# Kernel tuning notes

Measured on AMD Instinct MI355X. Metric: run time of the kernel, lower is better.

The kernel has to match this reference:

```python
"""Two-layer hybrid decoder trunk with adaLN conditioning.

Layer 0 (even): one combined input projection feeds two parallel head groups:
  A = short gated convolution  y_a = Bg * conv3(Cg * xa)   (8 channel groups x 128)
  B = chunked causal spatial-gating MLP  y_b = u * (tril(W_s) norm(v) + b)  (8 head groups x 128, chunks of 128)
  each branch is multiplied by its own SiLU gate path, then concatenated -> one output projection.
Layer 1 (odd): stick-breaking attention (16 heads x 64, QK-norm, no positional encoding,
  strictly causal), multiplied by a SiLU gate path -> output projection.
Every layer: x += gate(c) * mixer(RMSNorm(x) * (1 + scale(c)) + shift(c)).

Inputs:  x (BATCH, SEQ, D_MODEL) f32, c (BATCH, D_MODEL) f32, plus weights.
Output:  (BATCH, SEQ, D_MODEL).
"""
import jax, jax.numpy as jnp
from jax import lax

D_MODEL = 1024
BATCH = 2
SEQ = 8192
DEPTH = 2

D_A = D_MODEL
CONV_W = 3
D_B = D_MODEL
DH_B = 128
G_B = D_B // DH_B
CHUNK = 128
D_C = D_MODEL
DH_C = 64
H_C = D_C // DH_C
QBLK = 128

IN_AB = 4 * D_A + 3 * D_B
IN_C = 4 * D_C
N_EVEN = (DEPTH + 1) // 2
N_ODD = DEPTH // 2
EPS = 1e-6


def rms_norm(x, g):
    xf = x.astype(jnp.float32)
    y = xf * lax.rsqrt(jnp.mean(xf * xf, axis=-1, keepdims=True) + EPS)
    return (y * g.astype(jnp.float32)).astype(x.dtype)


def conv_sgmlp_mixer(h, w_in, conv_w, sg_norm, sg_w, sg_b, w_out):
    """Parallel head groups A (short gated conv) and B (chunked spatial gating)."""
    bsz, s, _ = h.shape
    proj = h @ w_in
    cuts = [D_A, 2 * D_A, 3 * D_A, 4 * D_A, 4 * D_A + D_B, 4 * D_A + 2 * D_B]
    a_b, a_c, a_x, a_z, b_u, b_v, b_z = jnp.split(proj, cuts, axis=-1)
    conv = lax.conv_general_dilated(
        a_c * a_x, conv_w[:, None, :].astype(h.dtype), window_strides=(1,),
        padding=[(CONV_W - 1, 0)], dimension_numbers=('NWC', 'WIO', 'NWC'),
        feature_group_count=D_A)
    y_a = a_b * conv * jax.nn.silu(a_z)
    nc = s // CHUNK
    v = rms_norm(b_v.reshape(bsz, nc, CHUNK, G_B, DH_B), sg_norm)
    mask = jnp.tril(jnp.ones((CHUNK, CHUNK), dtype=bool))
    w_s = jnp.where(mask[None], sg_w, 0.0)
    sgate = jnp.einsum('gts,bcsgd->bctgd', w_s, v) + sg_b.T[:, :, None]
    y_b = b_u * sgate.reshape(bsz, s, D_B) * jax.nn.silu(b_z)
    return jnp.concatenate([y_a, y_b], axis=-1) @ w_out


def stick_breaking_attention(q, k, v):
    """q, k, v: (B, S, H, dh). A[t,s] = beta_ts * prod_{s<j<t}(1 - beta_tj), s < t."""
    bsz, s, h, dh = q.shape
    nb = s // QBLK
    qf = q.astype(jnp.float32) * (dh ** -0.5)
    kf = k.astype(jnp.float32)
    vf = v.astype(jnp.float32)
    q_blocks = qf.reshape(bsz, nb, QBLK, h, dh).transpose(1, 0, 2, 3, 4)
    key_pos = jnp.arange(s)

    def block(args):
        qb, i = args
        qpos = i * QBLK + jnp.arange(QBLK)
        z = jnp.einsum('bthd,bshd->bhts', qb, kf)
        causal = key_pos[None, :] < qpos[:, None]
        log_beta = jax.nn.log_sigmoid(z)
        log_1mb = jnp.where(causal, log_beta - z, 0.0)
        suffix = lax.cumsum(log_1mb, axis=3, reverse=True) - log_1mb
        w = jnp.where(causal, jnp.exp(log_beta + suffix), 0.0)
        return jnp.einsum('bhts,bshd->bthd', w, vf)

    out = lax.map(block, (q_blocks, jnp.arange(nb)))
    return out.transpose(1, 0, 2, 3, 4).reshape(bsz, s, h, dh).astype(q.dtype)


def stick_breaking_mixer(h, w_in, q_norm, k_norm, w_out):
    bsz, s, _ = h.shape
    q, k, v, z = jnp.split(h @ w_in, 4, axis=-1)
    q = rms_norm(q.reshape(bsz, s, H_C, DH_C), q_norm)
    k = rms_norm(k.reshape(bsz, s, H_C, DH_C), k_norm)
    v = v.reshape(bsz, s, H_C, DH_C)
    o = stick_breaking_attention(q, k, v).reshape(bsz, s, D_C)
    return (o * jax.nn.silu(z)) @ w_out


def setup_inputs(seed: int = 0) -> dict:
    key = jax.random.key(seed)
    ks = jax.random.split(key, 16)

    def nrm(k, shape, scale):
        return jax.random.normal(k, shape, jnp.float32) * scale

    return {
        "x": nrm(ks[0], (BATCH, SEQ, D_MODEL), 1.0),
        "c": nrm(ks[1], (BATCH, D_MODEL), 1.0),
        "ln_g": 1.0 + nrm(ks[2], (DEPTH, D_MODEL), 0.1),
        "ada_w": nrm(ks[3], (DEPTH, D_MODEL, 3 * D_MODEL), D_MODEL ** -0.5),
        "ada_b": nrm(ks[4], (DEPTH, 3 * D_MODEL), 0.1),
        "w_in_ab": nrm(ks[5], (N_EVEN, D_MODEL, IN_AB), D_MODEL ** -0.5),
        "conv_w": nrm(ks[6], (N_EVEN, CONV_W, D_A), CONV_W ** -0.5),
        "sg_norm": 1.0 + nrm(ks[7], (N_EVEN, G_B, DH_B), 0.1),
        "sg_w": nrm(ks[8], (N_EVEN, G_B, CHUNK, CHUNK), CHUNK ** -0.5),
        "sg_b": 1.0 + nrm(ks[9], (N_EVEN, G_B, CHUNK), 0.1),
        "w_out_ab": nrm(ks[10], (N_EVEN, D_A + D_B, D_MODEL), (D_A + D_B) ** -0.5),
        "w_in_c": nrm(ks[11], (N_ODD, D_MODEL, IN_C), D_MODEL ** -0.5),
        "q_norm": 1.0 + nrm(ks[12], (N_ODD, DH_C), 0.1),
        "k_norm": 1.0 + nrm(ks[13], (N_ODD, DH_C), 0.1),
        "w_out_c": nrm(ks[14], (N_ODD, D_C, D_MODEL), D_C ** -0.5),
    }


def reference(x, c, ln_g, ada_w, ada_b, w_in_ab, conv_w, sg_norm, sg_w, sg_b,
              w_out_ab, w_in_c, q_norm, k_norm, w_out_c):
    c_act = jax.nn.silu(c)
    for l in range(DEPTH):
        mod = c_act @ ada_w[l] + ada_b[l]
        shift, scale, gate = jnp.split(mod, 3, axis=-1)
        h = rms_norm(x, ln_g[l]) * (1.0 + scale[:, None, :]) + shift[:, None, :]
        i = l // 2
        if l % 2 == 0:
            out = conv_sgmlp_mixer(h, w_in_ab[i], conv_w[i], sg_norm[i], sg_w[i],
                                   sg_b[i], w_out_ab[i])
        else:
            out = stick_breaking_mixer(h, w_in_c[i], q_norm[i], k_norm[i], w_out_c[i])
        x = x + gate[:, None, :] * out
    return x
```

## Files before the change

### kernel.hip

```cpp
#include <hip/hip_runtime.h>
#include <hip/hip_cooperative_groups.h>
#include <cstdio>
#include <cstdint>
namespace cg = cooperative_groups;

#ifndef MK_MULTI
#define MK_MULTI 0
#endif

#define LAS __attribute__((address_space(3)))
typedef unsigned short bf16_t;
typedef short bf16x8 __attribute__((ext_vector_type(8)));
typedef float f32x4 __attribute__((ext_vector_type(4)));
typedef float f32x16 __attribute__((ext_vector_type(16)));
typedef unsigned u32x4 __attribute__((ext_vector_type(4)));
typedef unsigned u32x2 __attribute__((ext_vector_type(2)));

constexpr int BATCH = 2, SEQ = 8192, D = 1024, M = BATCH * SEQ;
constexpr int IN_AB = 7168, IN_C = 4096;
constexpr float EPS = 1e-6f;
constexpr int NWAVES = 8, NTHR = 512;
constexpr float LOG2E = 1.4426950408889634f;

constexpr size_t MiB = 1u << 20;
constexpr size_t WS_CTL = 0, CTL_ZERO_BYTES = 64 * 1024;
constexpr size_t WS_MOD = 1 * MiB;
constexpr size_t WS_WAB = 2 * MiB;
constexpr size_t WS_WOAB = 16 * MiB;
constexpr size_t WS_WC = 20 * MiB;
constexpr size_t WS_WOC = 28 * MiB;
constexpr size_t WS_U = 32 * MiB, WS_G = 64 * MiB, WS_UZ = 96 * MiB, WS_V = 128 * MiB;
constexpr size_t WS_H0 = 160 * MiB;
constexpr size_t WS_Y = 160 * MiB;
constexpr size_t WS_X1 = 32 * MiB;
constexpr size_t WS_H1 = 96 * MiB;
constexpr size_t WS_Q = 128 * MiB, WS_K = 160 * MiB, WS_Z = 192 * MiB, WS_VT = 224 * MiB;
constexpr size_t WS_OZ = 96 * MiB;
constexpr size_t WS_END = 256 * MiB;
static_assert(WS_G - WS_U == (size_t)M * D * 2 && WS_UZ - WS_G == (size_t)M * D * 2 && WS_V - WS_UZ == (size_t)M * D * 2 && WS_K - WS_Q == (size_t)M * D * 2 && WS_Z - WS_K == (size_t)M * D * 2, "contiguous activations");

constexpr int LDS_BYTES = 147456;

typedef float f32x2_t __attribute__((ext_vector_type(2))); typedef __bf16 bf16x2_t __attribute__((ext_vector_type(2)));
__device__ __forceinline__ unsigned cvt_pk_bf16(float lo, float hi) { f32x2_t v = {lo, hi}; bf16x2_t b = __builtin_convertvector(v, bf16x2_t); return __builtin_bit_cast(unsigned, b); }
__device__ __forceinline__ float bf_lo(unsigned u) { return __uint_as_float(u << 16); }
__device__ __forceinline__ float bf_hi(unsigned u) { return __uint_as_float(u & 0xffff0000u); }
__device__ __forceinline__ float fast_exp2(float x) { return __builtin_amdgcn_exp2f(x); }
__device__ __forceinline__ float fast_log2(float x) { return __builtin_amdgcn_logf(x); }
__device__ __forceinline__ float fast_rcp(float x) { return __builtin_amdgcn_rcpf(x); }
__device__ __forceinline__ float silu_f(float v) { return v * fast_rcp(1.0f + fast_exp2(-LOG2E * v)); }

namespace pg8 {
constexpr int BM = 256, BK = 64, HALF = 128, HTB = HALF * BK * 2, STAGE_BYTES = 8 * HTB, NXCD = 8, WGM = 8;
__host__ __device__ __forceinline__ int lds_byte(int r, int c) { const int st = (r >> 4) * 2 + (c >> 5), rr = r & 15, cc = c & 31, ob = rr * 64 + cc * 2; return st * 1024 + (ob ^ (((ob >> 9) & 1) << 5)); }
__host__ __device__ __forceinline__ void stage_rc(int b, int& R, int& C) { const int st = b / 1024, sb = b % 1024, swz = sb ^ (((sb >> 9) & 1) << 5); R = (st >> 1) * 16 + swz / 64; C = (st & 1) * 32 + (swz % 64) / 2; }
__host__ __device__ __forceinline__ int perm32(int rho) { const int n = rho >> 4, i = rho & 15; return 8 * (i >> 2) + 4 * n + (i & 3); }

struct Unit { int pm, pn, sel; };
struct Sched2 {
    const bf16_t *A0, *B0, *A1, *B1; int nM0, nN0, nwg0, nM1, nN1, nwg1, G, c, K;
    __device__ void init(const bf16_t* a0, const bf16_t* b0, int m0, int n0, const bf16_t* a1, const bf16_t* b1, int m1, int n1, int K_, int G_, int c_) {
        A0 = a0; B0 = b0; nM0 = m0 / BM; nN0 = n0 / BM; nwg0 = nM0 * nN0; A1 = a1; B1 = b1; nM1 = m1 / BM; nN1 = n1 / BM; nwg1 = nM1 * nN1; K = K_; G = G_; c = c_; }
    __device__ static void map(int wgid, int nM, int nN, int& pm, int& pn) {
        const int nwg = nM * nN; { const int q = nwg / NXCD, r = nwg % NXCD, xcd = wgid % NXCD, off = wgid / NXCD; wgid = (xcd < r ? xcd * (q + 1) : r * (q + 1) + (xcd - r) * q) + off; }
        const int nig = WGM * nN, gid = wgid / nig, fm = gid * WGM, gsz = (nM - fm) < WGM ? (nM - fm) : WGM;
        pm = fm + ((wgid % nig) % gsz); pn = (wgid % nig) / gsz; }
    __device__ bool next(int i, Unit& u) const {
        const int L = i * G + c;
        if (L < nwg0) { map(L, nM0, nN0, u.pm, u.pn); u.sel = 0; return true; }
        if (L < nwg0 + nwg1) { map(L - nwg0, nM1, nN1, u.pm, u.pn); u.sel = 1; return true; }
        return false; }
    __device__ __forceinline__ const char* baseA(const Unit& u) const { return (const char*)(u.sel ? A1 : A0) + (size_t)u.pm * BM * K * 2; }
    __device__ __forceinline__ const char* baseB(const Unit& u) const { return (const char*)(u.sel ? B1 : B0) + (size_t)u.pn * BM * K * 2; }
};

template <class Epi, bool ALIGN_EPI, bool SP2>
__device__ __forceinline__ void gemm_phase(LAS unsigned char* lds, const Sched2& S, const Epi& E) {
    const int tid = threadIdx.x, wid = __builtin_amdgcn_readfirstlane(tid >> 6), lane = tid & 63, wr = wid >> 2, wc = wid & 3, fr = lane & 15, fq = lane >> 4;
    const int K = S.K, nt = K / BK;
    unsigned voffA[2], voffB[2];
#pragma unroll
    for (int i = 0; i < 2; ++i) { int R, C; stage_rc(tid * 16 + i * 8192, R, C); const int Rb = Epi::PERM ? ((R & ~31) + perm32(R & 31)) : R;
        voffA[i] = (unsigned)(R * K + C) * 2u; voffB[i] = (unsigned)(Rb * K + C) * 2u; }
    const size_t kstep = (size_t)(BK * 2);
    const size_t hstep = (size_t)HALF * K * 2;
    const unsigned ldsw = (unsigned)wid * 1024u;
    const int aoff = lds_byte(wr * 64 + fr, fq * 8), boff = lds_byte(wc * 32 + fr, fq * 8);
#define PG8_SA(b, h) (((b) * 2 + (h)) * HTB)
#define PG8_SB(b, h) ((4 + (b) * 2 + (h)) * HTB)
#define PG8_STAGE(bufoff, gbase, voff) do { _Pragma("unroll") for (int _i = 0; _i < 2; ++_i) \
        __builtin_amdgcn_global_load_lds((const unsigned*)((const char*)(gbase) + (voff)[_i]), (LAS unsigned*)(lds + (bufoff) + ldsw + _i * 8192), 16, 0, 0); } while (0)
#define PG8_LDA(dst, b, h) do { _Pragma("unroll") for (int m = 0; m < 4; ++m) _Pragma("unroll") for (int k = 0; k < 2; ++k) dst[m][k] = *(const LAS bf16x8*)(lds + PG8_SA(b, h) + aoff + m * 2048 + k * 1024); } while (0)
#define PG8_LDB(dst, b, h) do { _Pragma("unroll") for (int n = 0; n < 2; ++n) _Pragma("unroll") for (int k = 0; k < 2; ++k) dst[n][k] = *(const LAS bf16x8*)(lds + PG8_SB(b, h) + boff + n * 2048 + k * 1024); } while (0)
#define PG8_MMA(ai, bj, At, Bt) do { __builtin_amdgcn_s_setprio(1); _Pragma("unroll") for (int m = 0; m < 4; ++m) _Pragma("unroll") for (int n = 0; n < 2; ++n) _Pragma("unroll") for (int k = 0; k < 2; ++k) \
        acc[ai][bj][m][n] = __builtin_amdgcn_mfma_f32_16x16x32_bf16(Bt[n][k], At[m][k], acc[ai][bj][m][n], 0, 0, 0); __builtin_amdgcn_s_setprio(0); } while (0)
#define PG8_WAIT_V(n) asm volatile("s_waitcnt vmcnt(" #n ")" ::: "memory")
#define PG8_WAIT_L(n) asm volatile("s_waitcnt lgkmcnt(" #n ")" ::: "memory")
#define PG8_BAR __builtin_amdgcn_s_barrier()
#define PG8_SCHED __builtin_amdgcn_sched_barrier(0)
    Unit cur, nxt; int ui = 0;
    if (!S.next(0, cur)) return;
    f32x4 acc[2][2][4][2];
#pragma unroll
    for (int a = 0; a < 2; ++a)
#pragma unroll
        for (int b = 0; b < 2; ++b)
#pragma unroll
            for (int m = 0; m < 4; ++m)
#pragma unroll
                for (int n = 0; n < 2; ++n) acc[a][b][m][n] = (f32x4){0.f, 0.f, 0.f, 0.f};
    bf16x8 At[4][2], B0[2][2], B1[2][2];
    const char* cA = S.baseA(cur); const char* cB = S.baseB(cur);
    if constexpr (SP2) {
        PG8_STAGE(PG8_SB(0, 0), cB, voffB); PG8_STAGE(PG8_SB(0, 1), cB + hstep, voffB); PG8_STAGE(PG8_SA(0, 0), cA, voffA); PG8_STAGE(PG8_SA(0, 1), cA + hstep, voffA);
        if (wr == 1) PG8_BAR;
        PG8_WAIT_V(2); PG8_BAR;
        PG8_STAGE(PG8_SB(1, 0), cB + kstep, voffB); PG8_STAGE(PG8_SA(1, 0), cA + kstep, voffA); PG8_STAGE(PG8_SB(1, 1), cB + hstep + kstep, voffB);
        PG8_WAIT_V(6); PG8_BAR;
    } else {
        PG8_STAGE(PG8_SB(0, 0), cB, voffB); PG8_STAGE(PG8_SA(0, 0), cA, voffA); PG8_STAGE(PG8_SB(0, 1), cB + hstep, voffB); PG8_STAGE(PG8_SA(0, 1), cA + hstep, voffA);
        if (wr == 1) PG8_BAR;
        PG8_WAIT_V(4); PG8_BAR;
        PG8_STAGE(PG8_SB(1, 0), cB + kstep, voffB); PG8_STAGE(PG8_SA(1, 0), cA + kstep, voffA); PG8_STAGE(PG8_SB(1, 1), cB + hstep + kstep, voffB);
        PG8_WAIT_V(6); PG8_BAR;
    }
    for (;;) {
        const bool has_next = S.next(ui + 1, nxt);
        const char* nA = has_next ? S.baseA(nxt) : cA; const char* nB = has_next ? S.baseB(nxt) : cB;
        for (int t = 0; t < nt; t += 2) {
            const bool last = (t == nt - 2);
            const char* a1 = cA + (size_t)(t + 1) * kstep;
            const char* a2 = last ? nA : cA + (size_t)(t + 2) * kstep; const char* b2 = last ? nB : cB + (size_t)(t + 2) * kstep;
            const char* a3 = a2 + kstep; const char* b3 = b2 + kstep;
            if constexpr (SP2) {
            PG8_LDB(B0, 0, 0); PG8_LDB(B1, 0, 1); PG8_SCHED; PG8_LDA(At, 0, 0); PG8_STAGE(PG8_SA(1, 1), a1 + hstep, voffA);
            PG8_WAIT_V(8); PG8_WAIT_L(0); PG8_BAR; PG8_MMA(0, 0, At, B0); PG8_MMA(0, 1, At, B1); PG8_BAR; PG8_SCHED;
            PG8_LDA(At, 0, 1); PG8_STAGE(PG8_SB(0, 0), b2, voffB); PG8_STAGE(PG8_SB(0, 1), b2 + hstep, voffB); PG8_STAGE(PG8_SA(0, 0), a2, voffA);
            PG8_WAIT_V(8); PG8_WAIT_L(0); PG8_BAR; PG8_MMA(1, 0, At, B0); PG8_MMA(1, 1, At, B1); PG8_BAR; PG8_SCHED;
            PG8_LDB(B0, 1, 0); PG8_LDB(B1, 1, 1); PG8_SCHED; PG8_LDA(At, 1, 0); PG8_STAGE(PG8_SA(0, 1), a2 + hstep, voffA);
            PG8_WAIT_V(8); PG8_WAIT_L(0); PG8_BAR; PG8_MMA(0, 0, At, B0); PG8_MMA(0, 1, At, B1); PG8_BAR; PG8_SCHED;
            PG8_LDA(At, 1, 1); PG8_STAGE(PG8_SB(1, 0), b3, voffB); PG8_STAGE(PG8_SB(1, 1), b3 + hstep, voffB); PG8_STAGE(PG8_SA(1, 0), a3, voffA);
            PG8_WAIT_V(8); PG8_WAIT_L(0); PG8_BAR; PG8_MMA(1, 0, At, B0); PG8_MMA(1, 1, At, B1); PG8_BAR; PG8_SCHED;
            } else {
            PG8_LDB(B0, 0, 0); PG8_SCHED; PG8_LDA(At, 0, 0); PG8_STAGE(PG8_SA(1, 1), a1 + hstep, voffA);
            PG8_WAIT_L(8); PG8_BAR; PG8_WAIT_L(0); PG8_MMA(0, 0, At, B0); PG8_BAR; PG8_SCHED;
            PG8_LDB(B1, 0, 1); PG8_STAGE(PG8_SB(0, 0), b2, voffB);
            PG8_BAR; PG8_WAIT_L(0); PG8_MMA(0, 1, At, B1); PG8_BAR;
            PG8_LDA(At, 0, 1); PG8_STAGE(PG8_SA(0, 0), a2, voffA);
            PG8_BAR; PG8_WAIT_L(0); PG8_MMA(1, 0, At, B0); PG8_BAR; PG8_SCHED;
            PG8_STAGE(PG8_SB(0, 1), b2 + hstep, voffB);
            PG8_WAIT_V(6); PG8_BAR; PG8_MMA(1, 1, At, B1); PG8_BAR;
            PG8_LDB(B0, 1, 0); PG8_SCHED; PG8_LDA(At, 1, 0); PG8_STAGE(PG8_SA(0, 1), a2 + hstep, voffA);
            PG8_WAIT_L(8); PG8_BAR; PG8_WAIT_L(0); PG8_MMA(0, 0, At, B0); PG8_BAR; PG8_SCHED;
            PG8_LDB(B1, 1, 1); PG8_STAGE(PG8_SB(1, 0), b3, voffB);
            PG8_BAR; PG8_WAIT_L(0); PG8_MMA(0, 1, At, B1); PG8_BAR;
            PG8_LDA(At, 1, 1); PG8_STAGE(PG8_SA(1, 0), a3, voffA);
            PG8_BAR; PG8_WAIT_L(0); PG8_MMA(1, 0, At, B0); PG8_BAR; PG8_SCHED;
            PG8_STAGE(PG8_SB(1, 1), b3 + hstep, voffB);
            PG8_WAIT_V(6); PG8_BAR; PG8_MMA(1, 1, At, B1); PG8_BAR;
            }
        }
        if constexpr (ALIGN_EPI) { if (wr == 0) PG8_BAR; }
        E(acc, cur, wr, wc, fr, fq);
        if (!has_next) break;
#pragma unroll
        for (int a = 0; a < 2; ++a)
#pragma unroll
            for (int b = 0; b < 2; ++b)
#pragma unroll
                for (int m = 0; m < 4; ++m)
#pragma unroll
                    for (int n = 0; n < 2; ++n) acc[a][b][m][n] = (f32x4){0.f, 0.f, 0.f, 0.f};
        cur = nxt; cA = nA; cB = nB; ++ui;
        if constexpr (ALIGN_EPI) { if (wr == 1) PG8_BAR; }
    }
    PG8_WAIT_V(0);
    if constexpr (!ALIGN_EPI) { if (wr == 0) PG8_BAR; }
    PG8_BAR;
#undef PG8_SA
#undef PG8_SB
#undef PG8_STAGE
#undef PG8_LDA
#undef PG8_LDB
#undef PG8_MMA
#undef PG8_WAIT_V
#undef PG8_WAIT_L
#undef PG8_BAR
#undef PG8_SCHED
}

struct EpiP1 {
    static constexpr bool PERM = true;
    bf16_t* U;
    __device__ __forceinline__ void operator()(const f32x4 (&acc)[2][2][4][2], const Unit& u, int wr, int wc, int fr, int fq) const {
        const int row0 = u.pm * BM + wr * 64 + fr;
        bf16_t* O = U + (size_t)(u.pn >> 3) * ((size_t)M * D);
        if (u.pn < 24) {
            const bool act = u.pn >= 8;
            const int col0 = (u.pn & 7) * 128 + wc * 32 + 8 * fq;
#pragma unroll
            for (int ai = 0; ai < 2; ++ai)
#pragma unroll
                for (int m = 0; m < 4; ++m) { bf16_t* rowp = O + (size_t)(row0 + ai * HALF + m * 16) * D + col0;
                    f32x4 a0 = acc[ai][0][m][0], a1 = acc[ai][0][m][1], b0 = acc[ai][1][m][0], b1 = acc[ai][1][m][1];
                    if (act) {
#pragma unroll
                        for (int j = 0; j < 4; ++j) { b0[j] = silu_f(b0[j]); b1[j] = silu_f(b1[j]); } }
                    a0 = a0 * b0; a1 = a1 * b1;
                    u32x4 w; w.x = cvt_pk_bf16(a0[0], a0[1]); w.y = cvt_pk_bf16(a0[2], a0[3]); w.z = cvt_pk_bf16(a1[0], a1[1]); w.w = cvt_pk_bf16(a1[2], a1[3]);
                    *(u32x4*)rowp = w; }
        } else {
            const int col0 = (u.pn - 24) * 256 + wc * 32 + 8 * fq;
#pragma unroll
            for (int ai = 0; ai < 2; ++ai)
#pragma unroll
                for (int m = 0; m < 4; ++m) { bf16_t* rowp = O + (size_t)(row0 + ai * HALF + m * 16) * D + col0;
#pragma unroll
                    for (int bj = 0; bj < 2; ++bj) { const f32x4 v0 = acc[ai][bj][m][0], v1 = acc[ai][bj][m][1];
                        u32x4 w; w.x = cvt_pk_bf16(v0[0], v0[1]); w.y = cvt_pk_bf16(v0[2], v0[3]); w.z = cvt_pk_bf16(v1[0], v1[1]); w.w = cvt_pk_bf16(v1[2], v1[3]);
                        *(u32x4*)(rowp + bj * HALF) = w; } }
        }
    }
};
struct EpiP5 {
    static constexpr bool PERM = true;
    bf16_t *Q, *VT; const float *qn, *kn;
    __device__ __forceinline__ void operator()(const f32x4 (&acc)[2][2][4][2], const Unit& u, int wr, int wc, int fr, int fq) const {
        const int row0 = u.pm * BM + wr * 64 + fr;
        if (u.sel == 1) {
            const int col0 = u.pn * BM + wc * 32 + 8 * fq;
#pragma unroll
            for (int ai = 0; ai < 2; ++ai)
#pragma unroll
                for (int m = 0; m < 4; ++m) { bf16_t* rowp = VT + (size_t)(row0 + ai * HALF + m * 16) * M + col0;
#pragma unroll
                    for (int bj = 0; bj < 2; ++bj) { const f32x4 v0 = acc[ai][bj][m][0], v1 = acc[ai][bj][m][1];
                        u32x4 w; w.x = cvt_pk_bf16(v0[0], v0[1]); w.y = cvt_pk_bf16(v0[2], v0[3]); w.z = cvt_pk_bf16(v1[0], v1[1]); w.w = cvt_pk_bf16(v1[2], v1[3]);
                        *(u32x4*)(rowp + bj * HALF) = w; } }
        } else if (u.pn >= 8) {
            const int col0 = (u.pn - 8) * BM + wc * 32 + 8 * fq;
#pragma unroll
            for (int ai = 0; ai < 2; ++ai)
#pragma unroll
                for (int m = 0; m < 4; ++m) { bf16_t* rowp = Q + 2 * (size_t)M * D + (size_t)(row0 + ai * HALF + m * 16) * D + col0;
#pragma unroll
                    for (int bj = 0; bj < 2; ++bj) { f32x4 v0 = acc[ai][bj][m][0], v1 = acc[ai][bj][m][1];
#pragma unroll
                        for (int j = 0; j < 4; ++j) { v0[j] = silu_f(v0[j]); v1[j] = silu_f(v1[j]); }
                        u32x4 w; w.x = cvt_pk_bf16(v0[0], v0[1]); w.y = cvt_pk_bf16(v0[2], v0[3]); w.z = cvt_pk_bf16(v1[0], v1[1]); w.w = cvt_pk_bf16(v1[2], v1[3]);
                        *(u32x4*)(rowp + bj * HALF) = w; } }
        } else {
            const bool isq = u.pn < 4; bf16_t* O = Q + (size_t)(u.pn >> 2) * ((size_t)M * D); const float* nw = qn; if (!isq) nw = kn; const float sc = isq ? (LOG2E * 0.125f) : 1.0f;
            const int col0 = (u.pn & 3) * BM + 64 * wc + 8 * fq;
            f32x4 w4[2][2];
#pragma unroll
            for (int bj = 0; bj < 2; ++bj)
#pragma unroll
                for (int n = 0; n < 2; ++n) w4[bj][n] = *(const f32x4*)(nw + 32 * bj + 8 * fq + 4 * n);
#pragma unroll
            for (int ai = 0; ai < 2; ++ai)
#pragma unroll
                for (int m = 0; m < 4; ++m) {
                    float ss = 0.f;
#pragma unroll
                    for (int bj = 0; bj < 2; ++bj)
#pragma unroll
                        for (int n = 0; n < 2; ++n) { const f32x4 v = acc[ai][bj][m][n]; ss += (v[0] * v[0] + v[1] * v[1]) + (v[2] * v[2] + v[3] * v[3]); }
                    ss += __shfl_xor(ss, 16); ss += __shfl_xor(ss, 32);
                    const float rs = __builtin_amdgcn_rsqf(ss * (1.0f / 64.0f) + EPS) * sc;
                    bf16_t* rowp = O + (size_t)(row0 + ai * HALF + m * 16) * D + col0;
#pragma unroll
                    for (int bj = 0; bj < 2; ++bj) { const f32x4 v0 = acc[ai][bj][m][0] * rs * w4[bj][0], v1 = acc[ai][bj][m][1] * rs * w4[bj][1];
                        u32x4 w; w.x = cvt_pk_bf16(v0[0], v0[1]); w.y = cvt_pk_bf16(v0[2], v0[3]); w.z = cvt_pk_bf16(v1[0], v1[1]); w.w = cvt_pk_bf16(v1[2], v1[3]);
                        *(u32x4*)(rowp + 32 * bj) = w; } }
        }
    }
};
struct EpiRes {
    static constexpr bool PERM = false;
    const float* base; float* out; const float* gate;
    __device__ __forceinline__ void operator()(const f32x4 (&acc)[2][2][4][2], const Unit& u, int wr, int wc, int fr, int fq) const {
        const int row0 = u.pm * BM + wr * 64 + fr, col0 = u.pn * BM + wc * 32 + 4 * fq;
        const float* gp = gate + ((u.pm * BM) / SEQ) * 3072 + col0;
        f32x4 gv[2][2];
#pragma unroll
        for (int bj = 0; bj < 2; ++bj)
#pragma unroll
            for (int n = 0; n < 2; ++n) gv[bj][n] = *(const f32x4*)(gp + bj * HALF + n * 16);
#pragma unroll
        for (int ai = 0; ai < 2; ++ai)
#pragma unroll
            for (int m = 0; m < 4; ++m) { const size_t off = (size_t)(row0 + ai * HALF + m * 16) * D + col0;
#pragma unroll
                for (int bj = 0; bj < 2; ++bj)
#pragma unroll
                    for (int n = 0; n < 2; ++n) { const f32x4 bs = *(const f32x4*)(base + off + bj * HALF + n * 16);
                        *(f32x4*)(out + off + bj * HALF + n * 16) = bs + gv[bj][n] * acc[ai][bj][m][n]; } }
    }
};
}

#define XB_TMO      128
#define XB_XCNT(j)  (256  + 64 * (j))
#define XB_XSUB(j)  (1280 + 64 * (j))
#define XB_XGEN(j)  (2304 + 64 * (j))
#define XB_TOP      3328
#define XB_TOPGEN   3392
#define XCD_BAR_WORDS 3456
#define XB_SPIN_CAP (1u << 18)
__device__ __forceinline__ unsigned xb_ld(unsigned* p)              { return __hip_atomic_load(p, __ATOMIC_RELAXED, __HIP_MEMORY_SCOPE_AGENT); }
__device__ __forceinline__ unsigned xb_add(unsigned* p, unsigned v) { return __hip_atomic_fetch_add(p, v, __ATOMIC_RELAXED, __HIP_MEMORY_SCOPE_AGENT); }
__device__ __forceinline__ unsigned xb_xcc_id() { return (unsigned)__builtin_amdgcn_s_getreg((3 << 11) | 20) & 0xFu; }
#define XB_SPIN(cond, bar) do { unsigned _sp = 0; while (cond) { __builtin_amdgcn_s_sleep(1); \
    if ((++_sp & 255u) == 0u) { if (xb_ld(&(bar)[XB_TMO])) break; if (_sp > XB_SPIN_CAP) { atomicAdd(&(bar)[XB_TMO], 1u); break; } } } } while (0)
struct XcdBarrier { unsigned* bar; unsigned x; volatile LAS unsigned* st; };
__device__ __forceinline__ XcdBarrier xcd_barrier_post(unsigned* bar, volatile LAS unsigned* st) {
    XcdBarrier b; b.bar = bar; b.x = xb_xcc_id(); b.st = st;
    if (threadIdx.x == 0) (void)xb_add(&bar[XB_XCNT(b.x)], 1u);
    return b;
}
__device__ __forceinline__ void xcd_barrier_complete(unsigned* bar, unsigned x, unsigned& nloc, unsigned& nx) {
    const unsigned G = gridDim.x * gridDim.y * gridDim.z;
    unsigned sum, cnt, mine, sp = 0u;
    for (;;) {
        sum = 0u; cnt = 0u; mine = 0u;
#pragma unroll
        for (unsigned j = 0; j < 16; ++j) { const unsigned c = xb_ld(&bar[XB_XCNT(j)]); sum += c; cnt += (c > 0u) ? 1u : 0u; mine = (j == x) ? c : mine; }
        if (sum == G) break;
        __builtin_amdgcn_s_sleep(1);
        if ((++sp & 255u) == 0u) { if (xb_ld(&bar[XB_TMO])) break; if (sp > XB_SPIN_CAP) { atomicAdd(&bar[XB_TMO], 1u); break; } }
    }
    nloc = mine > 0u ? mine : 1u; nx = cnt > 0u ? cnt : 1u;
}
__device__ __forceinline__ void xcd_barrier(const XcdBarrier& b) {
    asm volatile("s_waitcnt vmcnt(0)" ::: "memory");
    __syncthreads();
    if (threadIdx.x == 0) {
        unsigned* bar = b.bar;
        __builtin_amdgcn_s_waitcnt(0);
        unsigned nloc = b.st[0], nx = b.st[1];
        if (nloc == 0u) { xcd_barrier_complete(bar, b.x, nloc, nx); b.st[0] = nloc; b.st[1] = nx; }
        const unsigned old = xb_add(&bar[XB_XSUB(b.x)], 1u);
        const unsigned gen = old / nloc;
        if (old + 1u == (gen + 1u) * nloc) {
            __builtin_amdgcn_fence(__ATOMIC_RELEASE, "agent");
            asm volatile("s_waitcnt vmcnt(0)" ::: "memory");
            const unsigned og = xb_add(&bar[XB_TOP], 1u);
            const unsigned tg = og / nx;
            if (og + 1u == (tg + 1u) * nx) xb_add(&bar[XB_TOPGEN], 1u);
            else XB_SPIN(xb_ld(&bar[XB_TOPGEN]) == tg, bar);
            __builtin_amdgcn_fence(__ATOMIC_ACQUIRE, "agent");
            xb_add(&bar[XB_XGEN(b.x)], 1u);
            asm volatile("s_waitcnt vmcnt(0)" ::: "memory");
        } else {
            XB_SPIN(xb_ld(&bar[XB_XGEN(b.x)]) == gen, bar);
            __builtin_amdgcn_fence(__ATOMIC_ACQUIRE, "agent");
            asm volatile("s_waitcnt vmcnt(0)" ::: "memory");
        }
    }
    __syncthreads();
}

struct Args {
    const float *x, *c, *ln_g, *ada_w, *ada_b, *w_in_ab, *conv_w, *sg_norm, *sg_w, *sg_b, *w_out_ab, *w_in_c, *q_norm, *k_norm, *w_out_c;
    float* out; unsigned char* ws; int ph_lo, ph_hi;
};

__device__ __forceinline__ int ab_row(int c) {
    const int seg = c >> 10, cc = c & 1023, t = cc >> 7, r = cc & 127;
    switch (seg) {
        case 1: return 256 * t + r;
        case 2: return 256 * t + 128 + r;
        case 0: return 256 * (8 + t) + r;
        case 3: return 256 * (8 + t) + 128 + r;
        case 4: return 256 * (16 + t) + r;
        case 6: return 256 * (16 + t) + 128 + r;
        default: return 256 * 24 + cc;
    }
}
__device__ __forceinline__ int c_row(int c) {
    const int seg = c >> 10, cc = c & 1023;
    if (seg == 2) return 3072 + cc;
    if (seg == 3) return 2048 + cc;
    const int tile = cc >> 8, ct = cc & 255, hh = ct >> 6, bj = (ct >> 5) & 1, i = ct & 31;
    return seg * 1024 + tile * 256 + 128 * bj + 32 * hh + i;
}
template <int MODE>
__device__ __forceinline__ void p0_transpose_item(const float* W, int K, int N, bf16_t* WT, LAS float* scr, int item, int lane) {
    const int nblk = N / 32, kb = item / nblk, nb = item % nblk, k0 = 64 * kb, n0 = 32 * nb;
    const int rb = MODE == 1 ? ab_row(n0) : (MODE == 2 ? c_row(n0) : n0);
#pragma unroll 8
    for (int i = 0; i < 32; ++i) { const int kk = 2 * i + (lane >> 5); scr[kk * 33 + (lane & 31)] = W[(size_t)(k0 + kk) * N + n0 + (lane & 31)]; }
    asm volatile("s_waitcnt lgkmcnt(0)" ::: "memory");
    const int c = lane & 7;
#pragma unroll
    for (int j = 0; j < 4; ++j) { const int n = (lane >> 3) + 8 * j; const LAS float* s = scr + (8 * c) * 33 + n;
        u32x4 o; o.x = cvt_pk_bf16(s[0 * 33], s[1 * 33]); o.y = cvt_pk_bf16(s[2 * 33], s[3 * 33]); o.z = cvt_pk_bf16(s[4 * 33], s[5 * 33]); o.w = cvt_pk_bf16(s[6 * 33], s[7 * 33]);
        *(u32x4*)(WT + (size_t)(rb + n) * K + k0 + 8 * c) = o; }
    asm volatile("s_waitcnt lgkmcnt(0)" ::: "memory");
}

__device__ __forceinline__ float wave_sum(float v) {
#pragma unroll
    for (int o = 1; o < 64; o <<= 1) v += __shfl_xor(v, o);
    return v;
}
__device__ __forceinline__ void rms_phase(const float* X, const float* g, const float* mod  , bf16_t* H, int gw, int NGW, int lane) {
    for (int b = 0; b < BATCH; ++b) {
        f32x4 mul[4], sh[4];
#pragma unroll
        for (int j = 0; j < 4; ++j) { const int col = 4 * lane + 256 * j; const f32x4 gg = *(const f32x4*)(g + col), sc = *(const f32x4*)(mod + b * 3072 + 1024 + col);
            sh[j] = *(const f32x4*)(mod + b * 3072 + col); mul[j] = gg * (sc + 1.0f); }
        for (int r = gw; r < SEQ; r += NGW) {
            const size_t m = (size_t)b * SEQ + r;
            const f32x4* xr = (const f32x4*)(X + m * D) + lane;
            f32x4 v[4]; float s = 0.f;
#pragma unroll
            for (int j = 0; j < 4; ++j) { v[j] = xr[64 * j]; s += (v[j].x * v[j].x + v[j].y * v[j].y) + (v[j].z * v[j].z + v[j].w * v[j].w); }
            const float rstd = __builtin_amdgcn_rsqf(wave_sum(s) * (1.f / D) + EPS);
            u32x2* o8 = (u32x2*)(H + m * D) + lane;
#pragma unroll
            for (int j = 0; j < 4; ++j) { const f32x4 o = v[j] * rstd * mul[j] + sh[j]; u32x2 w; w.x = cvt_pk_bf16(o.x, o.y); w.y = cvt_pk_bf16(o.z, o.w); o8[64 * j] = w; }
        }
    }
}

__device__ __forceinline__ void mixer_phase(LAS unsigned char* lds, const bf16_t* U, const bf16_t* Gt, const bf16_t* UZ, const bf16_t* V, const float* conv_w, const float* sg_norm,
                                            const float* sg_w, const float* sg_b, bf16_t* Y, int vcu, int G) {
    const int tid = threadIdx.x, lane = tid & 63, w = __builtin_amdgcn_readfirstlane(tid >> 6), fr = lane & 15, fq = lane >> 4;
    constexpr int PT = 136;
    LAS bf16_t* VNT = (LAS bf16_t*)lds;
    LAS bf16_t* WL = (LAS bf16_t*)(lds + 128 * PT * 2);
    LAS float* SG = (LAS float*)lds;
    for (int unit = vcu; unit < BATCH * 64 * 8; unit += G) {
        const int g = unit & 7, cch = (unit >> 3) & 63, b = unit >> 9; const size_t r0 = (size_t)b * SEQ + cch * 128;
        { const int c8 = tid & 15, rg = tid >> 4, ch = 128 * g + 8 * c8; const size_t row = r0 + 4 * rg;
          float cw[3][8];
#pragma unroll
          for (int k = 0; k < 3; ++k) { const f32x4 a = *(const f32x4*)(conv_w + k * D + ch), bq = *(const f32x4*)(conv_w + k * D + ch + 4);
              cw[k][0] = a.x; cw[k][1] = a.y; cw[k][2] = a.z; cw[k][3] = a.w; cw[k][4] = bq.x; cw[k][5] = bq.y; cw[k][6] = bq.z; cw[k][7] = bq.w; }
          u32x4 ur[6];
          const bool halo0 = (cch == 0 && rg == 0);
#pragma unroll
          for (int i = 0; i < 6; ++i) { if (i < 2 && halo0) ur[i] = (u32x4){0u, 0u, 0u, 0u}; else ur[i] = *(const u32x4*)(U + (row + i - 2) * D + ch); }
#pragma unroll
          for (int i = 0; i < 4; ++i) { const u32x4 gv = *(const u32x4*)(Gt + (row + i) * D + ch); float o[8];
#pragma unroll
              for (int p = 0; p < 4; ++p) { const unsigned u0 = ur[i][p], u1 = ur[i + 1][p], u2 = ur[i + 2][p];
                  o[2 * p] = bf_lo(gv[p]) * (cw[0][2 * p] * bf_lo(u0) + cw[1][2 * p] * bf_lo(u1) + cw[2][2 * p] * bf_lo(u2));
                  o[2 * p + 1] = bf_hi(gv[p]) * (cw[0][2 * p + 1] * bf_hi(u0) + cw[1][2 * p + 1] * bf_hi(u1) + cw[2][2 * p + 1] * bf_hi(u2)); }
              u32x4 wv; wv.x = cvt_pk_bf16(o[0], o[1]); wv.y = cvt_pk_bf16(o[2], o[3]); wv.z = cvt_pk_bf16(o[4], o[5]); wv.w = cvt_pk_bf16(o[6], o[7]);
              *(u32x4*)(Y + (row + i) * 2048 + ch) = wv; }
        }
        { const int s = tid >> 2, qd = tid & 3; const bf16_t* vp = V + (r0 + s) * D + 128 * g + 32 * qd;
          float v[32]; float ss = 0.f;
#pragma unroll
          for (int i = 0; i < 4; ++i) { const u32x4 t = *(const u32x4*)(vp + 8 * i);
#pragma unroll
              for (int p = 0; p < 4; ++p) { v[8 * i + 2 * p] = bf_lo(t[p]); v[8 * i + 2 * p + 1] = bf_hi(t[p]); } }
#pragma unroll
          for (int i = 0; i < 32; ++i) ss += v[i] * v[i];
          ss += __shfl_xor(ss, 1); ss += __shfl_xor(ss, 2);
          const float rs = __builtin_amdgcn_rsqf(ss * (1.0f / 128.0f) + EPS);
          const float* nw = sg_norm + g * 128 + 32 * qd;
#pragma unroll
          for (int i = 0; i < 32; i += 2) { const unsigned pk = cvt_pk_bf16(v[i] * rs * nw[i], v[i + 1] * rs * nw[i + 1]);
              VNT[(32 * qd + i) * PT + s] = (bf16_t)(pk & 0xffffu); VNT[(32 * qd + i + 1) * PT + s] = (bf16_t)(pk >> 16); }
          const int t = tid >> 2, sq = tid & 3; const float* wp = sg_w + ((size_t)g * 128 + t) * 128 + 32 * sq;
#pragma unroll
          for (int i = 0; i < 4; ++i) { f32x4 a = *(const f32x4*)(wp + 8 * i), bq = *(const f32x4*)(wp + 8 * i + 4); const int s0 = 32 * sq + 8 * i;
              float e[8] = {a.x, a.y, a.z, a.w, bq.x, bq.y, bq.z, bq.w};
#pragma unroll
              for (int p = 0; p < 8; ++p) if (s0 + p > t) e[p] = 0.f;
              u32x4 wv; wv.x = cvt_pk_bf16(e[0], e[1]); wv.y = cvt_pk_bf16(e[2], e[3]); wv.z = cvt_pk_bf16(e[4], e[5]); wv.w = cvt_pk_bf16(e[6], e[7]);
              *(LAS u32x4*)(WL + t * PT + s0) = wv; }
        }
        __syncthreads();
        f32x4 acc[8];
#pragma unroll
        for (int tt = 0; tt < 8; ++tt) acc[tt] = (f32x4){0.f, 0.f, 0.f, 0.f};
#pragma unroll
        for (int ks = 0; ks < 4; ++ks) { const bf16x8 a = *(const LAS bf16x8*)(VNT + (16 * w + fr) * PT + 32 * ks + 8 * fq);
#pragma unroll
            for (int tt = 2 * ks; tt < 8; ++tt) { const bf16x8 bw = *(const LAS bf16x8*)(WL + (16 * tt + fr) * PT + 32 * ks + 8 * fq);
                acc[tt] = __builtin_amdgcn_mfma_f32_16x16x32_bf16(a, bw, acc[tt], 0, 0, 0); } }
        __syncthreads();
#pragma unroll
        for (int tt = 0; tt < 8; ++tt) { const int t = 16 * tt + fr; const float bb = sg_b[g * 128 + t];
            *(LAS f32x4*)(SG + t * 132 + 16 * w + 4 * fq) = acc[tt] + bb; }
        __syncthreads();
        { const int rr = tid >> 2, dq = tid & 3; const bf16_t* up = UZ + (r0 + rr) * D + 128 * g + 32 * dq; bf16_t* yp = Y + (r0 + rr) * 2048 + 1024 + 128 * g + 32 * dq;
#pragma unroll
          for (int i = 0; i < 4; ++i) { const u32x4 uz = *(const u32x4*)(up + 8 * i); const f32x4 s0 = *(const LAS f32x4*)(SG + rr * 132 + 32 * dq + 8 * i), s1 = *(const LAS f32x4*)(SG + rr * 132 + 32 * dq + 8 * i + 4);
              u32x4 wv; wv.x = cvt_pk_bf16(bf_lo(uz.x) * s0.x, bf_hi(uz.x) * s0.y); wv.y = cvt_pk_bf16(bf_lo(uz.y) * s0.z, bf_hi(uz.y) * s0.w);
              wv.z = cvt_pk_bf16(bf_lo(uz.z) * s1.x, bf_hi(uz.z) * s1.y); wv.w = cvt_pk_bf16(bf_lo(uz.w) * s1.z, bf_hi(uz.w) * s1.w);
              *(u32x4*)(yp + 8 * i) = wv; }
        }
        __syncthreads();
    }
}

__device__ __forceinline__ int crow(int i, int hi) { return (i & 3) + 8 * (i >> 2) + 4 * hi; }
__device__ __forceinline__ void attn_load_k(bf16x8 (&kf)[4], bool in_lds, LAS unsigned char* KL, int kl0, const bf16_t* kg, int ql, int hi) {
    if (in_lds) { const int r = kl0 + ql; LAS unsigned char* rp = KL + r * 128; const int sw = (r >> 1) & 7;
#pragma unroll
        for (int kk = 0; kk < 4; ++kk) kf[kk] = *(const LAS bf16x8*)(rp + (((2 * kk + hi) ^ sw) << 4));
    } else {
#pragma unroll
        for (int kk = 0; kk < 4; ++kk) kf[kk] = *(const bf16x8*)(kg + 16 * kk);
    }
}
__device__ __forceinline__ void attn_phase(LAS unsigned char* lds, const bf16_t* Q, const bf16_t* Kb, const bf16_t* VT, const bf16_t* Zs, bf16_t* OZ, int vcu, int G) {
    const int tid = threadIdx.x, lane = tid & 63, w = __builtin_amdgcn_readfirstlane(tid >> 6), ql = lane & 31, hi = lane >> 5;
    constexpr float STOP = 5.421010862427522e-20f;
    LAS unsigned char* KL = lds;
    LAS unsigned char* VL = lds + 65536;
    for (int unit = vcu; unit < BATCH * 16 * (SEQ / 256); unit += G) {
        const int qblk = unit & 31, h = (unit >> 5) & 15, b = unit >> 9;
        const size_t rowbase = (size_t)b * SEQ; const int q0b = 256 * qblk, kw0 = q0b >= 256 ? q0b - 256 : 0, nk = q0b + 256 - kw0;
#pragma unroll
        for (int i = 0; i < 8; ++i) { const int idx = tid + NTHR * i, r = idx >> 3, c = idx & 7;
            if (r < nk) { const u32x4 v = *(const u32x4*)(Kb + (rowbase + kw0 + r) * D + h * 64 + 8 * c); *(LAS u32x4*)(KL + r * 128 + ((c ^ ((r >> 1) & 7)) << 4)) = v; } }
#pragma unroll
        for (int i = 0; i < 8; ++i) { const int idx = tid + NTHR * i, d = idx >> 6, ch = idx & 63;
            if (8 * ch < nk) { u32x4 v = *(const u32x4*)(VT + (size_t)(h * 64 + d) * M + rowbase + kw0 + 8 * ch); const int gp = (2 * ch) ^ (d & 31);
                if (d & 1) { const u32x4 t = v; v.x = t.z; v.y = t.w; v.z = t.x; v.w = t.y; }
                *(LAS u32x4*)(VL + d * 1024 + ((gp & ~1) << 3)) = v; } }
        __syncthreads();
        const int qb = 8 * qblk + w, q0 = 32 * qb;
        bf16x8 qf[4];
        { const bf16_t* qp = Q + (rowbase + q0 + ql) * D + h * 64 + 8 * hi;
#pragma unroll
          for (int kk = 0; kk < 4; ++kk) qf[kk] = *(const bf16x8*)(qp + 16 * kk); }
        f32x16 o0, o1;
#pragma unroll
        for (int i = 0; i < 16; ++i) { o0[i] = 0.f; o1[i] = 0.f; }
        float carry = 1.f;
        bf16x8 kf[4];
        attn_load_k(kf, true, KL, q0 - kw0, nullptr, ql, hi);
        for (int kt = qb; kt >= 0; --kt) {
            const int key0 = 32 * kt; const bool in_lds = key0 >= kw0;
            u32x2 vf[2][2][2];
            if (in_lds) { const int g0 = ((key0 - kw0) >> 2) + hi;
#pragma unroll
                for (int dh = 0; dh < 2; ++dh) { LAS unsigned char* rp = VL + (32 * dh + ql) * 1024;
#pragma unroll
                    for (int s = 0; s < 2; ++s) { vf[dh][s][0] = *(const LAS u32x2*)(rp + (((g0 + 4 * s) ^ ql) << 3)); vf[dh][s][1] = *(const LAS u32x2*)(rp + (((g0 + 4 * s + 2) ^ ql) << 3)); } }
            } else { const bf16_t* vp = VT + (size_t)(h * 64 + ql) * M + rowbase + key0 + 4 * hi;
#pragma unroll
                for (int dh = 0; dh < 2; ++dh)
#pragma unroll
                    for (int s = 0; s < 2; ++s) { vf[dh][s][0] = *(const u32x2*)(vp + (size_t)dh * 32 * M + 16 * s); vf[dh][s][1] = *(const u32x2*)(vp + (size_t)dh * 32 * M + 16 * s + 8); } }
            bf16x8 kn[4];
            { const int kt2 = kt > 0 ? kt - 1 : 0; attn_load_k(kn, 32 * kt2 >= kw0, KL, 32 * kt2 - kw0, Kb + (rowbase + 32 * kt2 + ql) * D + h * 64 + 8 * hi, ql, hi); }
            f32x16 S;
#pragma unroll
            for (int i = 0; i < 16; ++i) S[i] = 0.f;
#pragma unroll
            for (int kk = 0; kk < 4; ++kk) S = __builtin_amdgcn_mfma_f32_32x32x16_bf16(kf[kk], qf[kk], S, 0, 0, 0);
            float be[16], om[16];
            const bool diag = (kt == qb);
#pragma unroll
            for (int i = 0; i < 16; ++i) { const float zc = __builtin_fmaxf(S[i], -126.0f); const float E = fast_exp2(-zc); float bv = fast_rcp(1.0f + E); float ov = E * bv;
                if (diag) { const bool valid = crow(i, hi) < ql; bv = valid ? bv : 0.f; ov = valid ? ov : 1.f; }
                be[i] = bv; om[i] = ov; }
            float gs[4], pg[4];
#pragma unroll
            for (int gi = 0; gi < 4; ++gi) { gs[gi] = (om[4 * gi] * om[4 * gi + 1]) * (om[4 * gi + 2] * om[4 * gi + 3]); pg[gi] = __shfl_xor(gs[gi], 32); }
            float run = carry; float wv[16];
#pragma unroll
            for (int gi = 3; gi >= 0; --gi) { const float base = hi == 0 ? run * pg[gi] : run;
                const float s3 = base, s2 = s3 * om[4 * gi + 3], s1 = s2 * om[4 * gi + 2], s0 = s1 * om[4 * gi + 1];
                wv[4 * gi + 3] = be[4 * gi + 3] * s3; wv[4 * gi + 2] = be[4 * gi + 2] * s2; wv[4 * gi + 1] = be[4 * gi + 1] * s1; wv[4 * gi] = be[4 * gi] * s0;
                run *= gs[gi] * pg[gi]; }
            carry = run;
#pragma unroll
            for (int s = 0; s < 2; ++s) { u32x4 pk; pk.x = cvt_pk_bf16(wv[8 * s], wv[8 * s + 1]); pk.y = cvt_pk_bf16(wv[8 * s + 2], wv[8 * s + 3]); pk.z = cvt_pk_bf16(wv[8 * s + 4], wv[8 * s + 5]); pk.w = cvt_pk_bf16(wv[8 * s + 6], wv[8 * s + 7]);
                const bf16x8 pf = __builtin_bit_cast(bf16x8, pk);
                { u32x4 a; a.x = vf[0][s][0].x; a.y = vf[0][s][0].y; a.z = vf[0][s][1].x; a.w = vf[0][s][1].y; o0 = __builtin_amdgcn_mfma_f32_32x32x16_bf16(__builtin_bit_cast(bf16x8, a), pf, o0, 0, 0, 0); }
                { u32x4 a; a.x = vf[1][s][0].x; a.y = vf[1][s][0].y; a.z = vf[1][s][1].x; a.w = vf[1][s][1].y; o1 = __builtin_amdgcn_mfma_f32_32x32x16_bf16(__builtin_bit_cast(bf16x8, a), pf, o1, 0, 0, 0); } }
#pragma unroll
            for (int kk = 0; kk < 4; ++kk) kf[kk] = kn[kk];
            if (__all(carry < STOP)) break;
        }
        const bf16_t* zp = Zs + (rowbase + q0 + ql) * D + h * 64 + 4 * hi; bf16_t* op = OZ + (rowbase + q0 + ql) * D + h * 64 + 4 * hi;
#pragma unroll
        for (int g4 = 0; g4 < 4; ++g4) {
            { const u32x2 zz = *(const u32x2*)(zp + 8 * g4); u32x2 wo; wo.x = cvt_pk_bf16(o0[4 * g4] * bf_lo(zz.x), o0[4 * g4 + 1] * bf_hi(zz.x)); wo.y = cvt_pk_bf16(o0[4 * g4 + 2] * bf_lo(zz.y), o0[4 * g4 + 3] * bf_hi(zz.y)); *(u32x2*)(op + 8 * g4) = wo; }
            { const u32x2 zz = *(const u32x2*)(zp + 32 + 8 * g4); u32x2 wo; wo.x = cvt_pk_bf16(o1[4 * g4] * bf_lo(zz.x), o1[4 * g4 + 1] * bf_hi(zz.x)); wo.y = cvt_pk_bf16(o1[4 * g4 + 2] * bf_lo(zz.y), o1[4 * g4 + 3] * bf_hi(zz.y)); *(u32x2*)(op + 32 + 8 * g4) = wo; }
        }
        __syncthreads();
    }
}

constexpr int N_PHASES = 9;
__global__ void __launch_bounds__(NTHR, 2) hybrid_fwd(Args a) {
    extern __shared__ __attribute__((aligned(16))) unsigned char lds_raw[];
    LAS unsigned char* lds = (LAS unsigned char*)lds_raw;
    const int tid = threadIdx.x, lane = tid & 63, wave = __builtin_amdgcn_readfirstlane(tid >> 6);
    const int G = gridDim.x, bx = blockIdx.x;
    const int vcu = (G % 8 == 0) ? (bx % 8) * (G / 8) + bx / 8 : bx;
    const int gw = vcu * NWAVES + wave, NGW = G * NWAVES;
    unsigned char* ws = a.ws;
    float* MOD = (float*)(ws + WS_MOD);
    bf16_t* WAB = (bf16_t*)(ws + WS_WAB); bf16_t* WOAB = (bf16_t*)(ws + WS_WOAB); bf16_t* WC = (bf16_t*)(ws + WS_WC); bf16_t* WOC = (bf16_t*)(ws + WS_WOC);
    bf16_t* H0 = (bf16_t*)(ws + WS_H0); bf16_t* Y = (bf16_t*)(ws + WS_Y);
    bf16_t* Ub = (bf16_t*)(ws + WS_U); bf16_t* Gb = (bf16_t*)(ws + WS_G); bf16_t* UZb = (bf16_t*)(ws + WS_UZ); bf16_t* Vb = (bf16_t*)(ws + WS_V);
    float* X1 = (float*)(ws + WS_X1); bf16_t* H1 = (bf16_t*)(ws + WS_H1);
    bf16_t* Qb = (bf16_t*)(ws + WS_Q); bf16_t* Kb = (bf16_t*)(ws + WS_K); bf16_t* Zb = (bf16_t*)(ws + WS_Z); bf16_t* VTb = (bf16_t*)(ws + WS_VT); bf16_t* OZb = (bf16_t*)(ws + WS_OZ);
    const int lo = a.ph_lo, hi = a.ph_hi;
#define IN(k) (lo <= (k) && (k) < hi)
    volatile LAS unsigned* bst = (volatile LAS unsigned*)(lds + 131072 + 320);
    if (tid < 4) bst[tid] = 0u;
    __syncthreads();
    XcdBarrier xbar; xbar.bar = (unsigned*)(ws + WS_CTL); xbar.x = 0; xbar.st = bst;
    if (hi - lo > 1) xbar = xcd_barrier_post((unsigned*)(ws + WS_CTL), bst);
#define SEAM(k) do { if (IN(k) && IN((k) + 1)) xcd_barrier(xbar); } while (0)

    if (IN(0)) {
        for (int task = bx; task < 192; task += G) {
            LAS float* sc_l = (LAS float*)lds; LAS float* red = sc_l + 2048;
            for (int i = tid; i < BATCH * D; i += NTHR) { const float v = a.c[i]; sc_l[i] = v / (1.0f + __expf(-v)); }
            __syncthreads();
            const int l = task / 96, n0 = (task % 96) * 32, kc = wave * 2 + (lane >> 5), n = n0 + (lane & 31);
            const float* W = a.ada_w + (size_t)l * D * 3072 + (size_t)(kc * 64) * 3072 + n;
            float a0 = 0.f, a1 = 0.f;
#pragma unroll 16
            for (int k = 0; k < 64; ++k) { const float wv = W[(size_t)k * 3072]; a0 += sc_l[kc * 64 + k] * wv; a1 += sc_l[D + kc * 64 + k] * wv; }
            red[(kc * 2 + 0) * 32 + (lane & 31)] = a0; red[(kc * 2 + 1) * 32 + (lane & 31)] = a1;
            __syncthreads();
            if (tid < 64) { const int b = tid >> 5, nn = tid & 31; float s = 0.f;
#pragma unroll
                for (int k = 0; k < 16; ++k) s += red[(k * 2 + b) * 32 + nn];
                MOD[(l * 2 + b) * 3072 + n0 + nn] = s + a.ada_b[l * 3072 + n0 + nn]; }
            __syncthreads();
        }
        LAS float* scr = (LAS float*)(lds + wave * 16384);
        constexpr int I_AB = (D / 64) * (IN_AB / 32), I_OAB = (2048 / 64) * (D / 32), I_C = (D / 64) * (IN_C / 32), I_OC = (D / 64) * (D / 32);
        for (int it = gw; it < I_AB + I_OAB + I_C + I_OC; it += NGW) {
            int r = it;
            if (r < I_AB) { p0_transpose_item<1>(a.w_in_ab, D, IN_AB, WAB, scr, r, lane); continue; } r -= I_AB;
            if (r < I_OAB) { p0_transpose_item<0>(a.w_out_ab, 2048, D, WOAB, scr, r, lane); continue; } r -= I_OAB;
            if (r < I_C) { p0_transpose_item<2>(a.w_in_c, D, IN_C, WC, scr, r, lane); continue; } r -= I_C;
            p0_transpose_item<0>(a.w_out_c, D, D, WOC, scr, r, lane);
        }
    }
    SEAM(0);
    if (IN(1)) rms_phase(a.x, a.ln_g, MOD, H0, gw, NGW, lane);
    SEAM(1);
    if (IN(2)) { pg8::Sched2 S; S.init(H0, WAB, M, IN_AB, nullptr, nullptr, 0, 0, D, G, bx);
        pg8::EpiP1 E{Ub}; pg8::gemm_phase<pg8::EpiP1, true, true>(lds, S, E); }
    SEAM(2);
    if (IN(3)) mixer_phase(lds, Ub, Gb, UZb, Vb, a.conv_w, a.sg_norm, a.sg_w, a.sg_b, Y, vcu, G);
    SEAM(3);
    if (IN(4)) { pg8::Sched2 S; S.init(Y, WOAB, M, D, nullptr, nullptr, 0, 0, 2048, G, bx);
        pg8::EpiRes E{a.x, X1, MOD + 2048}; pg8::gemm_phase<pg8::EpiRes, true, true>(lds, S, E); }
    SEAM(4);
    if (IN(5)) rms_phase(X1, a.ln_g + D, MOD + 2 * 3072, H1, gw, NGW, lane);
    SEAM(5);
    if (IN(6)) { pg8::Sched2 S; S.init(H1, WC, M, 3072, WC + (size_t)3072 * D, H1, D, M, D, G, bx);
        pg8::EpiP5 E{Qb, VTb, a.q_norm, a.k_norm}; pg8::gemm_phase<pg8::EpiP5, true, true>(lds, S, E); }
    SEAM(6);
    if (IN(7)) attn_phase(lds, Qb, Kb, VTb, Zb, OZb, vcu, G);
    SEAM(7);
    if (IN(8)) { pg8::Sched2 S; S.init(OZb, WOC, M, D, nullptr, nullptr, 0, 0, D, G, bx);
        pg8::EpiRes E{X1, a.out, MOD + 2 * 3072 + 2048}; pg8::gemm_phase<pg8::EpiRes, true, true>(lds, S, E); }
#undef IN
#undef SEAM
}

extern "C" void kernel_launch(void* const* d_in, const int* in_sizes, int n_in, void* d_out, int out_size, void* d_ws, size_t ws_size, hipStream_t stream) {
    static int grid = 0;
    if (grid == 0) {
        if (n_in != 15 || in_sizes[0] != M * D || out_size != M * D || ws_size < WS_END) { fprintf(stderr, "kernel_launch: unexpected problem geometry (n_in %d, ws %zu)\n", n_in, ws_size); grid = -1; return; }
        int dev = 0, cus = 0, per_cu = 0;
        (void)hipGetDevice(&dev); (void)hipDeviceGetAttribute(&cus, hipDeviceAttributeMultiprocessorCount, dev);
        if (hipFuncSetAttribute((const void*)hybrid_fwd, hipFuncAttributeMaxDynamicSharedMemorySize, LDS_BYTES) != hipSuccess) { fprintf(stderr, "kernel_launch: hipFuncSetAttribute failed\n"); grid = -1; return; }
        if (hipOccupancyMaxActiveBlocksPerMultiprocessor(&per_cu, (const void*)hybrid_fwd, NTHR, LDS_BYTES) != hipSuccess || per_cu < 1) { fprintf(stderr, "kernel_launch: occupancy query says %d\n", per_cu); per_cu = 1; }
        (void)hipGetLastError();
        grid = cus * per_cu;
    }
    if (grid < 0) return;
    Args a{};
    a.x = (const float*)d_in[0]; a.c = (const float*)d_in[1]; a.ln_g = (const float*)d_in[2]; a.ada_w = (const float*)d_in[3]; a.ada_b = (const float*)d_in[4];
    a.w_in_ab = (const float*)d_in[5]; a.conv_w = (const float*)d_in[6]; a.sg_norm = (const float*)d_in[7]; a.sg_w = (const float*)d_in[8]; a.sg_b = (const float*)d_in[9];
    a.w_out_ab = (const float*)d_in[10]; a.w_in_c = (const float*)d_in[11]; a.q_norm = (const float*)d_in[12]; a.k_norm = (const float*)d_in[13]; a.w_out_c = (const float*)d_in[14];
    a.out = (float*)d_out; a.ws = (unsigned char*)d_ws;
#if MK_MULTI
    for (int p = 0; p < N_PHASES; ++p) { a.ph_lo = p; a.ph_hi = p + 1; hipLaunchKernelGGL(hybrid_fwd, dim3(grid), dim3(NTHR), LDS_BYTES, stream, a); }
#else
    a.ph_lo = 0; a.ph_hi = N_PHASES;
    (void)hipMemsetAsync((char*)d_ws + WS_CTL, 0, CTL_ZERO_BYTES, stream);
    void* args[] = {&a};
    hipError_t e = hipLaunchCooperativeKernel((const void*)hybrid_fwd, dim3(grid), dim3(NTHR), args, LDS_BYTES, stream);
    if (e != hipSuccess) fprintf(stderr, "kernel_launch: cooperative launch failed: %s (grid %d)\n", hipGetErrorString(e), grid);
#endif
}
```

Measured before the change: 638.4 us.

## Fuse layer-1 RMSNorm into residual and QKV GEMM epilogues, pre-stage spatial weights

The layer-0 residual epilogue now stores x1 in bf16 and writes the modulated x1 straight into the layer-1 GEMM input. It also records per-row partial sums of squares, so the QKV epilogue applies the RMS normalization and the shift term afterward. The shift term is precomputed as shift @ W_in_c. This removes the standalone rms_phase and one grid barrier. Separately, the masked bf16 spatial-gating weights are precomputed once and staged into LDS only when the head group changes, the mixer loads are reordered to issue earlier, and the attention loop's K prefetch and Z loads are restructured. Storing the residual in bf16 and deferring normalization change numerics and add extra epilogue work.

```diff
diff --git a/kernel.hip b/kernel.hip
--- a/kernel.hip
+++ b/kernel.hip
@@ -29,6 +29,9 @@
 constexpr size_t WS_WOAB = 16 * MiB;
 constexpr size_t WS_WC = 20 * MiB;
 constexpr size_t WS_WOC = 28 * MiB;
+constexpr size_t WS_SSQ = 31 * MiB;
+constexpr size_t WS_SW = 1 * MiB + 65536;
+constexpr size_t WS_WTR = 30 * MiB;
 constexpr size_t WS_U = 32 * MiB, WS_G = 64 * MiB, WS_UZ = 96 * MiB, WS_V = 128 * MiB;
 constexpr size_t WS_H0 = 160 * MiB;
 constexpr size_t WS_Y = 160 * MiB;
@@ -225,26 +228,46 @@
 struct EpiP5 {
     static constexpr bool PERM = true;
     bf16_t *Q, *VT; const float *qn, *kn;
+    const float* ssq; const float* sw;
+    __device__ __forceinline__ float rstd_of(int token, int part  ) const { const f32x4 p = *(const f32x4*)(ssq + (size_t)token * 16 + 4 * part); return (p[0] + p[1]) + (p[2] + p[3]); }
     __device__ __forceinline__ void operator()(const f32x4 (&acc)[2][2][4][2], const Unit& u, int wr, int wc, int fr, int fq) const {
         const int row0 = u.pm * BM + wr * 64 + fr;
         if (u.sel == 1) {
-            const int col0 = u.pn * BM + wc * 32 + 8 * fq;
+            const int col0 = u.pn * BM + wc * 32 + 8 * fq, bt = (u.pn * BM) / SEQ;
+            float mine; { const int k = fr, tok = col0 + (k >> 3) * HALF + ((k >> 2) & 1) * 4 + (k & 3);
+                const float t = (rstd_of(tok, 0) + rstd_of(tok, 1)) + (rstd_of(tok, 2) + rstd_of(tok, 3)); mine = __builtin_amdgcn_rsqf(t * (1.0f / D) + EPS); }
+            f32x4 rs[2][2];
+#pragma unroll
+            for (int k = 0; k < 16; ++k) rs[k >> 3][(k >> 2) & 1][k & 3] = __shfl(mine, (fq << 4) | k);
 #pragma unroll
             for (int ai = 0; ai < 2; ++ai)
 #pragma unroll
-                for (int m = 0; m < 4; ++m) { bf16_t* rowp = VT + (size_t)(row0 + ai * HALF + m * 16) * M + col0;
-#pragma unroll
-                    for (int bj = 0; bj < 2; ++bj) { const f32x4 v0 = acc[ai][bj][m][0], v1 = acc[ai][bj][m][1];
+                for (int m = 0; m < 4; ++m) { const int hd = row0 + ai * HALF + m * 16; const float swv = sw[bt * 4096 + 2048 + hd]; bf16_t* rowp = VT + (size_t)hd * M + col0;
+#pragma unroll
+                    for (int bj = 0; bj < 2; ++bj) { const f32x4 v0 = acc[ai][bj][m][0] * rs[bj][0] + swv, v1 = acc[ai][bj][m][1] * rs[bj][1] + swv;
                         u32x4 w; w.x = cvt_pk_bf16(v0[0], v0[1]); w.y = cvt_pk_bf16(v0[2], v0[3]); w.z = cvt_pk_bf16(v1[0], v1[1]); w.w = cvt_pk_bf16(v1[2], v1[3]);
                         *(u32x4*)(rowp + bj * HALF) = w; } }
-        } else if (u.pn >= 8) {
+            return;
+        }
+        const int bt = (u.pm * BM) / SEQ;
+        float rs[2][4];
+#pragma unroll
+        for (int ai = 0; ai < 2; ++ai)
+#pragma unroll
+            for (int m = 0; m < 4; ++m) { float t = rstd_of(row0 + ai * HALF + m * 16, fq); t += __shfl_xor(t, 16); t += __shfl_xor(t, 32); rs[ai][m] = __builtin_amdgcn_rsqf(t * (1.0f / D) + EPS); }
+        if (u.pn >= 8) {
             const int col0 = (u.pn - 8) * BM + wc * 32 + 8 * fq;
+            f32x4 s4[2][2];
+#pragma unroll
+            for (int bj = 0; bj < 2; ++bj)
+#pragma unroll
+                for (int n = 0; n < 2; ++n) s4[bj][n] = *(const f32x4*)(sw + bt * 4096 + 3072 + col0 + bj * HALF + 4 * n);
 #pragma unroll
             for (int ai = 0; ai < 2; ++ai)
 #pragma unroll
                 for (int m = 0; m < 4; ++m) { bf16_t* rowp = Q + 2 * (size_t)M * D + (size_t)(row0 + ai * HALF + m * 16) * D + col0;
 #pragma unroll
-                    for (int bj = 0; bj < 2; ++bj) { f32x4 v0 = acc[ai][bj][m][0], v1 = acc[ai][bj][m][1];
+                    for (int bj = 0; bj < 2; ++bj) { f32x4 v0 = acc[ai][bj][m][0] * rs[ai][m] + s4[bj][0], v1 = acc[ai][bj][m][1] * rs[ai][m] + s4[bj][1];
 #pragma unroll
                         for (int j = 0; j < 4; ++j) { v0[j] = silu_f(v0[j]); v1[j] = silu_f(v1[j]); }
                         u32x4 w; w.x = cvt_pk_bf16(v0[0], v0[1]); w.y = cvt_pk_bf16(v0[2], v0[3]); w.z = cvt_pk_bf16(v1[0], v1[1]); w.w = cvt_pk_bf16(v1[2], v1[3]);
@@ -252,50 +275,58 @@
         } else {
             const bool isq = u.pn < 4; bf16_t* O = Q + (size_t)(u.pn >> 2) * ((size_t)M * D); const float* nw = qn; if (!isq) nw = kn; const float sc = isq ? (LOG2E * 0.125f) : 1.0f;
             const int col0 = (u.pn & 3) * BM + 64 * wc + 8 * fq;
-            f32x4 w4[2][2];
+            f32x4 w4[2][2], s4[2][2];
 #pragma unroll
             for (int bj = 0; bj < 2; ++bj)
 #pragma unroll
-                for (int n = 0; n < 2; ++n) w4[bj][n] = *(const f32x4*)(nw + 32 * bj + 8 * fq + 4 * n);
+                for (int n = 0; n < 2; ++n) { w4[bj][n] = *(const f32x4*)(nw + 32 * bj + 8 * fq + 4 * n); s4[bj][n] = *(const f32x4*)(sw + bt * 4096 + (u.pn >> 2) * 1024 + col0 + 32 * bj + 4 * n); }
 #pragma unroll
             for (int ai = 0; ai < 2; ++ai)
 #pragma unroll
                 for (int m = 0; m < 4; ++m) {
-                    float ss = 0.f;
+                    f32x4 v[2][2]; float ss = 0.f;
 #pragma unroll
                     for (int bj = 0; bj < 2; ++bj)
 #pragma unroll
-                        for (int n = 0; n < 2; ++n) { const f32x4 v = acc[ai][bj][m][n]; ss += (v[0] * v[0] + v[1] * v[1]) + (v[2] * v[2] + v[3] * v[3]); }
+                        for (int n = 0; n < 2; ++n) { v[bj][n] = acc[ai][bj][m][n] * rs[ai][m] + s4[bj][n]; const f32x4 t = v[bj][n]; ss += (t[0] * t[0] + t[1] * t[1]) + (t[2] * t[2] + t[3] * t[3]); }
                     ss += __shfl_xor(ss, 16); ss += __shfl_xor(ss, 32);
-                    const float rs = __builtin_amdgcn_rsqf(ss * (1.0f / 64.0f) + EPS) * sc;
+                    const float rq = __builtin_amdgcn_rsqf(ss * (1.0f / 64.0f) + EPS) * sc;
                     bf16_t* rowp = O + (size_t)(row0 + ai * HALF + m * 16) * D + col0;
 #pragma unroll
-                    for (int bj = 0; bj < 2; ++bj) { const f32x4 v0 = acc[ai][bj][m][0] * rs * w4[bj][0], v1 = acc[ai][bj][m][1] * rs * w4[bj][1];
+                    for (int bj = 0; bj < 2; ++bj) { const f32x4 v0 = v[bj][0] * rq * w4[bj][0], v1 = v[bj][1] * rq * w4[bj][1];
                         u32x4 w; w.x = cvt_pk_bf16(v0[0], v0[1]); w.y = cvt_pk_bf16(v0[2], v0[3]); w.z = cvt_pk_bf16(v1[0], v1[1]); w.w = cvt_pk_bf16(v1[2], v1[3]);
                         *(u32x4*)(rowp + 32 * bj) = w; } }
         }
     }
 };
-struct EpiRes {
-    static constexpr bool PERM = false;
-    const float* base; float* out; const float* gate;
+template <bool STATS> struct EpiRes {
+    static constexpr bool PERM = true;
+    const void* base; void* out; const float* gate; const float* lng; const float* scale; bf16_t* xm; float* ssq;
     __device__ __forceinline__ void operator()(const f32x4 (&acc)[2][2][4][2], const Unit& u, int wr, int wc, int fr, int fq) const {
-        const int row0 = u.pm * BM + wr * 64 + fr, col0 = u.pn * BM + wc * 32 + 4 * fq;
-        const float* gp = gate + ((u.pm * BM) / SEQ) * 3072 + col0;
-        f32x4 gv[2][2];
+        const int row0 = u.pm * BM + wr * 64 + fr, col0 = u.pn * BM + wc * 32 + 8 * fq, bt = (u.pm * BM) / SEQ;
+        f32x4 gv[2][2], mv[2][2];
 #pragma unroll
         for (int bj = 0; bj < 2; ++bj)
 #pragma unroll
-            for (int n = 0; n < 2; ++n) gv[bj][n] = *(const f32x4*)(gp + bj * HALF + n * 16);
+            for (int n = 0; n < 2; ++n) { gv[bj][n] = *(const f32x4*)(gate + bt * 3072 + col0 + bj * HALF + 4 * n);
+                if (STATS) mv[bj][n] = *(const f32x4*)(lng + col0 + bj * HALF + 4 * n) * (*(const f32x4*)(scale + bt * 3072 + col0 + bj * HALF + 4 * n) + 1.0f); }
 #pragma unroll
         for (int ai = 0; ai < 2; ++ai)
 #pragma unroll
-            for (int m = 0; m < 4; ++m) { const size_t off = (size_t)(row0 + ai * HALF + m * 16) * D + col0;
-#pragma unroll
-                for (int bj = 0; bj < 2; ++bj)
-#pragma unroll
-                    for (int n = 0; n < 2; ++n) { const f32x4 bs = *(const f32x4*)(base + off + bj * HALF + n * 16);
-                        *(f32x4*)(out + off + bj * HALF + n * 16) = bs + gv[bj][n] * acc[ai][bj][m][n]; } }
+            for (int m = 0; m < 4; ++m) { const int row = row0 + ai * HALF + m * 16; const size_t off = (size_t)row * D + col0; float ss = 0.f;
+#pragma unroll
+                for (int bj = 0; bj < 2; ++bj) { f32x4 b0, b1;
+                    if (STATS) { b0 = *(const f32x4*)((const float*)base + off + bj * HALF); b1 = *(const f32x4*)((const float*)base + off + bj * HALF + 4); }
+                    else { const u32x4 t = *(const u32x4*)((const bf16_t*)base + off + bj * HALF); b0 = (f32x4){bf_lo(t.x), bf_hi(t.x), bf_lo(t.y), bf_hi(t.y)}; b1 = (f32x4){bf_lo(t.z), bf_hi(t.z), bf_lo(t.w), bf_hi(t.w)}; }
+                    const f32x4 o0 = b0 + gv[bj][0] * acc[ai][bj][m][0], o1 = b1 + gv[bj][1] * acc[ai][bj][m][1];
+                    if (STATS) { u32x4 w; w.x = cvt_pk_bf16(o0[0], o0[1]); w.y = cvt_pk_bf16(o0[2], o0[3]); w.z = cvt_pk_bf16(o1[0], o1[1]); w.w = cvt_pk_bf16(o1[2], o1[3]);
+                        *(u32x4*)((bf16_t*)out + off + bj * HALF) = w;
+                        ss += (o0[0] * o0[0] + o0[1] * o0[1]) + (o0[2] * o0[2] + o0[3] * o0[3]) + (o1[0] * o1[0] + o1[1] * o1[1]) + (o1[2] * o1[2] + o1[3] * o1[3]);
+                        const f32x4 x0 = o0 * mv[bj][0], x1 = o1 * mv[bj][1];
+                        u32x4 w2; w2.x = cvt_pk_bf16(x0[0], x0[1]); w2.y = cvt_pk_bf16(x0[2], x0[3]); w2.z = cvt_pk_bf16(x1[0], x1[1]); w2.w = cvt_pk_bf16(x1[2], x1[3]);
+                        *(u32x4*)(xm + off + bj * HALF) = w2; }
+                    else { *(f32x4*)((float*)out + off + bj * HALF) = o0; *(f32x4*)((float*)out + off + bj * HALF + 4) = o1; } }
+                if (STATS) { ss += __shfl_xor(ss, 16); ss += __shfl_xor(ss, 32); if (fq == 0) ssq[(size_t)row * 16 + u.pn * 4 + wc] = ss; } }
     }
 };
 }
@@ -411,6 +442,7 @@
 #pragma unroll
         for (int j = 0; j < 4; ++j) { const int col = 4 * lane + 256 * j; const f32x4 gg = *(const f32x4*)(g + col), sc = *(const f32x4*)(mod + b * 3072 + 1024 + col);
             sh[j] = *(const f32x4*)(mod + b * 3072 + col); mul[j] = gg * (sc + 1.0f); }
+#pragma unroll 4
         for (int r = gw; r < SEQ; r += NGW) {
             const size_t m = (size_t)b * SEQ + r;
             const f32x4* xr = (const f32x4*)(X + m * D) + lane;
@@ -426,38 +458,40 @@
 }
 
 __device__ __forceinline__ void mixer_phase(LAS unsigned char* lds, const bf16_t* U, const bf16_t* Gt, const bf16_t* UZ, const bf16_t* V, const float* conv_w, const float* sg_norm,
-                                            const float* sg_w, const float* sg_b, bf16_t* Y, int vcu, int G) {
+                                            const bf16_t* WTR, const float* sg_b, bf16_t* Y, int vcu, int G) {
     const int tid = threadIdx.x, lane = tid & 63, w = __builtin_amdgcn_readfirstlane(tid >> 6), fr = lane & 15, fq = lane >> 4;
     constexpr int PT = 136;
     LAS bf16_t* VNT = (LAS bf16_t*)lds;
     LAS bf16_t* WL = (LAS bf16_t*)(lds + 128 * PT * 2);
-    LAS float* SG = (LAS float*)lds;
+    LAS float* SG = (LAS float*)(lds + 2 * 128 * PT * 2);
+    int g_staged = -1;
+    const int c8 = tid & 15, rg = tid >> 4;
+    const int s = tid >> 2, qd = tid & 3;
     for (int unit = vcu; unit < BATCH * 64 * 8; unit += G) {
         const int g = unit & 7, cch = (unit >> 3) & 63, b = unit >> 9; const size_t r0 = (size_t)b * SEQ + cch * 128;
-        { const int c8 = tid & 15, rg = tid >> 4, ch = 128 * g + 8 * c8; const size_t row = r0 + 4 * rg;
-          float cw[3][8];
-#pragma unroll
-          for (int k = 0; k < 3; ++k) { const f32x4 a = *(const f32x4*)(conv_w + k * D + ch), bq = *(const f32x4*)(conv_w + k * D + ch + 4);
-              cw[k][0] = a.x; cw[k][1] = a.y; cw[k][2] = a.z; cw[k][3] = a.w; cw[k][4] = bq.x; cw[k][5] = bq.y; cw[k][6] = bq.z; cw[k][7] = bq.w; }
-          u32x4 ur[6];
-          const bool halo0 = (cch == 0 && rg == 0);
-#pragma unroll
-          for (int i = 0; i < 6; ++i) { if (i < 2 && halo0) ur[i] = (u32x4){0u, 0u, 0u, 0u}; else ur[i] = *(const u32x4*)(U + (row + i - 2) * D + ch); }
-#pragma unroll
-          for (int i = 0; i < 4; ++i) { const u32x4 gv = *(const u32x4*)(Gt + (row + i) * D + ch); float o[8];
-#pragma unroll
-              for (int p = 0; p < 4; ++p) { const unsigned u0 = ur[i][p], u1 = ur[i + 1][p], u2 = ur[i + 2][p];
-                  o[2 * p] = bf_lo(gv[p]) * (cw[0][2 * p] * bf_lo(u0) + cw[1][2 * p] * bf_lo(u1) + cw[2][2 * p] * bf_lo(u2));
-                  o[2 * p + 1] = bf_hi(gv[p]) * (cw[0][2 * p + 1] * bf_hi(u0) + cw[1][2 * p + 1] * bf_hi(u1) + cw[2][2 * p + 1] * bf_hi(u2)); }
-              u32x4 wv; wv.x = cvt_pk_bf16(o[0], o[1]); wv.y = cvt_pk_bf16(o[2], o[3]); wv.z = cvt_pk_bf16(o[4], o[5]); wv.w = cvt_pk_bf16(o[6], o[7]);
-              *(u32x4*)(Y + (row + i) * 2048 + ch) = wv; }
-        }
-        { const int s = tid >> 2, qd = tid & 3; const bf16_t* vp = V + (r0 + s) * D + 128 * g + 32 * qd;
-          float v[32]; float ss = 0.f;
-#pragma unroll
-          for (int i = 0; i < 4; ++i) { const u32x4 t = *(const u32x4*)(vp + 8 * i);
-#pragma unroll
-              for (int p = 0; p < 4; ++p) { v[8 * i + 2 * p] = bf_lo(t[p]); v[8 * i + 2 * p + 1] = bf_hi(t[p]); } }
+        const int ch = 128 * g + 8 * c8; const size_t row = r0 + 4 * rg;
+        u32x4 ur[6], gv[4], vv[4], uz[4];
+        const bool halo0 = (cch == 0 && rg == 0);
+#pragma unroll
+        for (int i = 0; i < 4; ++i) vv[i] = *(const u32x4*)(V + (r0 + s) * D + 128 * g + 32 * qd + 8 * i);
+#pragma unroll
+        for (int i = 0; i < 6; ++i) { if (i < 2 && halo0) ur[i] = (u32x4){0u, 0u, 0u, 0u}; else ur[i] = *(const u32x4*)(U + (row + i - 2) * D + ch); }
+#pragma unroll
+        for (int i = 0; i < 4; ++i) gv[i] = *(const u32x4*)(Gt + (row + i) * D + ch);
+#pragma unroll
+        for (int i = 0; i < 4; ++i) uz[i] = *(const u32x4*)(UZ + (r0 + s) * D + 128 * g + 32 * qd + 8 * i);
+        if (g != g_staged) {
+            __syncthreads();
+            const bf16_t* wp = WTR + ((size_t)g * 128 + s) * 128 + 32 * qd;
+#pragma unroll
+            for (int i = 0; i < 4; ++i) *(LAS u32x4*)(WL + s * PT + 32 * qd + 8 * i) = *(const u32x4*)(wp + 8 * i);
+            g_staged = g;
+        }
+        { float v[32]; float ss = 0.f;
+#pragma unroll
+          for (int i = 0; i < 4; ++i)
+#pragma unroll
+              for (int p = 0; p < 4; ++p) { v[8 * i + 2 * p] = bf_lo(vv[i][p]); v[8 * i + 2 * p + 1] = bf_hi(vv[i][p]); }
 #pragma unroll
           for (int i = 0; i < 32; ++i) ss += v[i] * v[i];
           ss += __shfl_xor(ss, 1); ss += __shfl_xor(ss, 2);
@@ -466,14 +500,19 @@
 #pragma unroll
           for (int i = 0; i < 32; i += 2) { const unsigned pk = cvt_pk_bf16(v[i] * rs * nw[i], v[i + 1] * rs * nw[i + 1]);
               VNT[(32 * qd + i) * PT + s] = (bf16_t)(pk & 0xffffu); VNT[(32 * qd + i + 1) * PT + s] = (bf16_t)(pk >> 16); }
-          const int t = tid >> 2, sq = tid & 3; const float* wp = sg_w + ((size_t)g * 128 + t) * 128 + 32 * sq;
-#pragma unroll
-          for (int i = 0; i < 4; ++i) { f32x4 a = *(const f32x4*)(wp + 8 * i), bq = *(const f32x4*)(wp + 8 * i + 4); const int s0 = 32 * sq + 8 * i;
-              float e[8] = {a.x, a.y, a.z, a.w, bq.x, bq.y, bq.z, bq.w};
-#pragma unroll
-              for (int p = 0; p < 8; ++p) if (s0 + p > t) e[p] = 0.f;
-              u32x4 wv; wv.x = cvt_pk_bf16(e[0], e[1]); wv.y = cvt_pk_bf16(e[2], e[3]); wv.z = cvt_pk_bf16(e[4], e[5]); wv.w = cvt_pk_bf16(e[6], e[7]);
-              *(LAS u32x4*)(WL + t * PT + s0) = wv; }
+        }
+        { float cw[3][8];
+#pragma unroll
+          for (int k = 0; k < 3; ++k) { const f32x4 a = *(const f32x4*)(conv_w + k * D + ch), bq = *(const f32x4*)(conv_w + k * D + ch + 4);
+              cw[k][0] = a.x; cw[k][1] = a.y; cw[k][2] = a.z; cw[k][3] = a.w; cw[k][4] = bq.x; cw[k][5] = bq.y; cw[k][6] = bq.z; cw[k][7] = bq.w; }
+#pragma unroll
+          for (int i = 0; i < 4; ++i) { float o[8];
+#pragma unroll
+              for (int p = 0; p < 4; ++p) { const unsigned u0 = ur[i][p], u1 = ur[i + 1][p], u2 = ur[i + 2][p];
+                  o[2 * p] = bf_lo(gv[i][p]) * (cw[0][2 * p] * bf_lo(u0) + cw[1][2 * p] * bf_lo(u1) + cw[2][2 * p] * bf_lo(u2));
+                  o[2 * p + 1] = bf_hi(gv[i][p]) * (cw[0][2 * p + 1] * bf_hi(u0) + cw[1][2 * p + 1] * bf_hi(u1) + cw[2][2 * p + 1] * bf_hi(u2)); }
+              u32x4 wv; wv.x = cvt_pk_bf16(o[0], o[1]); wv.y = cvt_pk_bf16(o[2], o[3]); wv.z = cvt_pk_bf16(o[4], o[5]); wv.w = cvt_pk_bf16(o[6], o[7]);
+              *(u32x4*)(Y + (row + i) * 2048 + ch) = wv; }
         }
         __syncthreads();
         f32x4 acc[8];
@@ -484,20 +523,19 @@
 #pragma unroll
             for (int tt = 2 * ks; tt < 8; ++tt) { const bf16x8 bw = *(const LAS bf16x8*)(WL + (16 * tt + fr) * PT + 32 * ks + 8 * fq);
                 acc[tt] = __builtin_amdgcn_mfma_f32_16x16x32_bf16(a, bw, acc[tt], 0, 0, 0); } }
-        __syncthreads();
 #pragma unroll
         for (int tt = 0; tt < 8; ++tt) { const int t = 16 * tt + fr; const float bb = sg_b[g * 128 + t];
             *(LAS f32x4*)(SG + t * 132 + 16 * w + 4 * fq) = acc[tt] + bb; }
         __syncthreads();
-        { const int rr = tid >> 2, dq = tid & 3; const bf16_t* up = UZ + (r0 + rr) * D + 128 * g + 32 * dq; bf16_t* yp = Y + (r0 + rr) * 2048 + 1024 + 128 * g + 32 * dq;
-#pragma unroll
-          for (int i = 0; i < 4; ++i) { const u32x4 uz = *(const u32x4*)(up + 8 * i); const f32x4 s0 = *(const LAS f32x4*)(SG + rr * 132 + 32 * dq + 8 * i), s1 = *(const LAS f32x4*)(SG + rr * 132 + 32 * dq + 8 * i + 4);
-              u32x4 wv; wv.x = cvt_pk_bf16(bf_lo(uz.x) * s0.x, bf_hi(uz.x) * s0.y); wv.y = cvt_pk_bf16(bf_lo(uz.y) * s0.z, bf_hi(uz.y) * s0.w);
-              wv.z = cvt_pk_bf16(bf_lo(uz.z) * s1.x, bf_hi(uz.z) * s1.y); wv.w = cvt_pk_bf16(bf_lo(uz.w) * s1.z, bf_hi(uz.w) * s1.w);
+        { bf16_t* yp = Y + (r0 + s) * 2048 + 1024 + 128 * g + 32 * qd;
+#pragma unroll
+          for (int i = 0; i < 4; ++i) { const f32x4 s0 = *(const LAS f32x4*)(SG + s * 132 + 32 * qd + 8 * i), s1 = *(const LAS f32x4*)(SG + s * 132 + 32 * qd + 8 * i + 4);
+              u32x4 wv; wv.x = cvt_pk_bf16(bf_lo(uz[i].x) * s0.x, bf_hi(uz[i].x) * s0.y); wv.y = cvt_pk_bf16(bf_lo(uz[i].y) * s0.z, bf_hi(uz[i].y) * s0.w);
+              wv.z = cvt_pk_bf16(bf_lo(uz[i].z) * s1.x, bf_hi(uz[i].z) * s1.y); wv.w = cvt_pk_bf16(bf_lo(uz[i].w) * s1.z, bf_hi(uz[i].w) * s1.w);
               *(u32x4*)(yp + 8 * i) = wv; }
         }
-        __syncthreads();
-    }
+    }
+    __syncthreads();
 }
 
 __device__ __forceinline__ int crow(int i, int hi) { return (i & 3) + 8 * (i >> 2) + 4 * hi; }
@@ -515,29 +553,39 @@
     constexpr float STOP = 5.421010862427522e-20f;
     LAS unsigned char* KL = lds;
     LAS unsigned char* VL = lds + 65536;
-    for (int unit = vcu; unit < BATCH * 16 * (SEQ / 256); unit += G) {
-        const int qblk = unit & 31, h = (unit >> 5) & 15, b = unit >> 9;
-        const size_t rowbase = (size_t)b * SEQ; const int q0b = 256 * qblk, kw0 = q0b >= 256 ? q0b - 256 : 0, nk = q0b + 256 - kw0;
+    constexpr int NU = BATCH * 16 * (SEQ / 256);
+    u32x4 sk[8], sv[8];
+#define ATT_DECODE(u_, h_, rb_, q0b_, kw0_, nk_) const int h_ = ((u_) >> 5) & 15; const size_t rb_ = (size_t)((u_) >> 9) * SEQ; const int q0b_ = 256 * ((u_) & 31), kw0_ = q0b_ >= 256 ? q0b_ - 256 : 0, nk_ = q0b_ + 256 - kw0_;
+#define ATT_LOAD_STAGE(u_) do { ATT_DECODE(u_, h__, rb__, q0b__, kw0__, nk__) \
+        _Pragma("unroll") for (int i = 0; i < 8; ++i) { const int idx = tid + NTHR * i, r = idx >> 3, c = idx & 7; if (r < nk__) sk[i] = *(const u32x4*)(Kb + (rb__ + kw0__ + r) * D + h__ * 64 + 8 * c); } \
+        _Pragma("unroll") for (int i = 0; i < 8; ++i) { const int idx = tid + NTHR * i, d = idx >> 6, ch = idx & 63; if (8 * ch < nk__) sv[i] = *(const u32x4*)(VT + (size_t)(h__ * 64 + d) * M + rb__ + kw0__ + 8 * ch); } } while (0)
+    if (vcu < NU) ATT_LOAD_STAGE(vcu);
+    for (int unit = vcu; unit < NU; unit += G) {
+        ATT_DECODE(unit, h, rowbase, q0b, kw0, nk)
+        const int qblk = unit & 31;
+        const int qb = 8 * qblk + w, q0 = 32 * qb;
+        bf16x8 qf[4];
+        { const bf16_t* qp = Q + (rowbase + q0 + ql) * D + h * 64 + 8 * hi;
+#pragma unroll
+          for (int kk = 0; kk < 4; ++kk) qf[kk] = *(const bf16x8*)(qp + 16 * kk); }
+        u32x2 zz[8];
+        { const bf16_t* zp = Zs + (rowbase + q0 + ql) * D + h * 64 + 4 * hi;
+#pragma unroll
+          for (int g4 = 0; g4 < 4; ++g4) { zz[g4] = *(const u32x2*)(zp + 8 * g4); zz[4 + g4] = *(const u32x2*)(zp + 32 + 8 * g4); } }
 #pragma unroll
         for (int i = 0; i < 8; ++i) { const int idx = tid + NTHR * i, r = idx >> 3, c = idx & 7;
-            if (r < nk) { const u32x4 v = *(const u32x4*)(Kb + (rowbase + kw0 + r) * D + h * 64 + 8 * c); *(LAS u32x4*)(KL + r * 128 + ((c ^ ((r >> 1) & 7)) << 4)) = v; } }
+            if (r < nk) *(LAS u32x4*)(KL + r * 128 + ((c ^ ((r >> 1) & 7)) << 4)) = sk[i]; }
 #pragma unroll
         for (int i = 0; i < 8; ++i) { const int idx = tid + NTHR * i, d = idx >> 6, ch = idx & 63;
-            if (8 * ch < nk) { u32x4 v = *(const u32x4*)(VT + (size_t)(h * 64 + d) * M + rowbase + kw0 + 8 * ch); const int gp = (2 * ch) ^ (d & 31);
+            if (8 * ch < nk) { u32x4 v = sv[i]; const int gp = (2 * ch) ^ (d & 31);
                 if (d & 1) { const u32x4 t = v; v.x = t.z; v.y = t.w; v.z = t.x; v.w = t.y; }
                 *(LAS u32x4*)(VL + d * 1024 + ((gp & ~1) << 3)) = v; } }
         __syncthreads();
-        const int qb = 8 * qblk + w, q0 = 32 * qb;
-        bf16x8 qf[4];
-        { const bf16_t* qp = Q + (rowbase + q0 + ql) * D + h * 64 + 8 * hi;
-#pragma unroll
-          for (int kk = 0; kk < 4; ++kk) qf[kk] = *(const bf16x8*)(qp + 16 * kk); }
+        if (unit + G < NU) ATT_LOAD_STAGE(unit + G);
         f32x16 o0, o1;
 #pragma unroll
         for (int i = 0; i < 16; ++i) { o0[i] = 0.f; o1[i] = 0.f; }
         float carry = 1.f;
-        bf16x8 kf[4];
-        attn_load_k(kf, true, KL, q0 - kw0, nullptr, ql, hi);
         for (int kt = qb; kt >= 0; --kt) {
             const int key0 = 32 * kt; const bool in_lds = key0 >= kw0;
             u32x2 vf[2][2][2];
@@ -551,8 +599,8 @@
                 for (int dh = 0; dh < 2; ++dh)
 #pragma unroll
                     for (int s = 0; s < 2; ++s) { vf[dh][s][0] = *(const u32x2*)(vp + (size_t)dh * 32 * M + 16 * s); vf[dh][s][1] = *(const u32x2*)(vp + (size_t)dh * 32 * M + 16 * s + 8); } }
-            bf16x8 kn[4];
-            { const int kt2 = kt > 0 ? kt - 1 : 0; attn_load_k(kn, 32 * kt2 >= kw0, KL, 32 * kt2 - kw0, Kb + (rowbase + 32 * kt2 + ql) * D + h * 64 + 8 * hi, ql, hi); }
+            bf16x8 kf[4];
+            attn_load_k(kf, in_lds, KL, key0 - kw0, Kb + (rowbase + key0 + ql) * D + h * 64 + 8 * hi, ql, hi);
             f32x16 S;
 #pragma unroll
             for (int i = 0; i < 16; ++i) S[i] = 0.f;
@@ -579,18 +627,18 @@
                 const bf16x8 pf = __builtin_bit_cast(bf16x8, pk);
                 { u32x4 a; a.x = vf[0][s][0].x; a.y = vf[0][s][0].y; a.z = vf[0][s][1].x; a.w = vf[0][s][1].y; o0 = __builtin_amdgcn_mfma_f32_32x32x16_bf16(__builtin_bit_cast(bf16x8, a), pf, o0, 0, 0, 0); }
                 { u32x4 a; a.x = vf[1][s][0].x; a.y = vf[1][s][0].y; a.z = vf[1][s][1].x; a.w = vf[1][s][1].y; o1 = __builtin_amdgcn_mfma_f32_32x32x16_bf16(__builtin_bit_cast(bf16x8, a), pf, o1, 0, 0, 0); } }
-#pragma unroll
-            for (int kk = 0; kk < 4; ++kk) kf[kk] = kn[kk];
             if (__all(carry < STOP)) break;
         }
-        const bf16_t* zp = Zs + (rowbase + q0 + ql) * D + h * 64 + 4 * hi; bf16_t* op = OZ + (rowbase + q0 + ql) * D + h * 64 + 4 * hi;
+        bf16_t* op = OZ + (rowbase + q0 + ql) * D + h * 64 + 4 * hi;
 #pragma unroll
         for (int g4 = 0; g4 < 4; ++g4) {
-            { const u32x2 zz = *(const u32x2*)(zp + 8 * g4); u32x2 wo; wo.x = cvt_pk_bf16(o0[4 * g4] * bf_lo(zz.x), o0[4 * g4 + 1] * bf_hi(zz.x)); wo.y = cvt_pk_bf16(o0[4 * g4 + 2] * bf_lo(zz.y), o0[4 * g4 + 3] * bf_hi(zz.y)); *(u32x2*)(op + 8 * g4) = wo; }
-            { const u32x2 zz = *(const u32x2*)(zp + 32 + 8 * g4); u32x2 wo; wo.x = cvt_pk_bf16(o1[4 * g4] * bf_lo(zz.x), o1[4 * g4 + 1] * bf_hi(zz.x)); wo.y = cvt_pk_bf16(o1[4 * g4 + 2] * bf_lo(zz.y), o1[4 * g4 + 3] * bf_hi(zz.y)); *(u32x2*)(op + 32 + 8 * g4) = wo; }
+            { const u32x2 z2 = zz[g4]; u32x2 wo; wo.x = cvt_pk_bf16(o0[4 * g4] * bf_lo(z2.x), o0[4 * g4 + 1] * bf_hi(z2.x)); wo.y = cvt_pk_bf16(o0[4 * g4 + 2] * bf_lo(z2.y), o0[4 * g4 + 3] * bf_hi(z2.y)); *(u32x2*)(op + 8 * g4) = wo; }
+            { const u32x2 z2 = zz[4 + g4]; u32x2 wo; wo.x = cvt_pk_bf16(o1[4 * g4] * bf_lo(z2.x), o1[4 * g4 + 1] * bf_hi(z2.x)); wo.y = cvt_pk_bf16(o1[4 * g4 + 2] * bf_lo(z2.y), o1[4 * g4 + 3] * bf_hi(z2.y)); *(u32x2*)(op + 32 + 8 * g4) = wo; }
         }
         __syncthreads();
     }
+#undef ATT_DECODE
+#undef ATT_LOAD_STAGE
 }
 
 constexpr int N_PHASES = 9;
@@ -602,15 +650,15 @@
     const int vcu = (G % 8 == 0) ? (bx % 8) * (G / 8) + bx / 8 : bx;
     const int gw = vcu * NWAVES + wave, NGW = G * NWAVES;
     unsigned char* ws = a.ws;
-    float* MOD = (float*)(ws + WS_MOD);
+    float* MOD = (float*)(ws + WS_MOD); float* SWp = (float*)(ws + WS_SW); float* SSQ = (float*)(ws + WS_SSQ);
     bf16_t* WAB = (bf16_t*)(ws + WS_WAB); bf16_t* WOAB = (bf16_t*)(ws + WS_WOAB); bf16_t* WC = (bf16_t*)(ws + WS_WC); bf16_t* WOC = (bf16_t*)(ws + WS_WOC);
     bf16_t* H0 = (bf16_t*)(ws + WS_H0); bf16_t* Y = (bf16_t*)(ws + WS_Y);
     bf16_t* Ub = (bf16_t*)(ws + WS_U); bf16_t* Gb = (bf16_t*)(ws + WS_G); bf16_t* UZb = (bf16_t*)(ws + WS_UZ); bf16_t* Vb = (bf16_t*)(ws + WS_V);
-    float* X1 = (float*)(ws + WS_X1); bf16_t* H1 = (bf16_t*)(ws + WS_H1);
+    bf16_t* X1 = (bf16_t*)(ws + WS_X1); bf16_t* H1 = (bf16_t*)(ws + WS_H1);
     bf16_t* Qb = (bf16_t*)(ws + WS_Q); bf16_t* Kb = (bf16_t*)(ws + WS_K); bf16_t* Zb = (bf16_t*)(ws + WS_Z); bf16_t* VTb = (bf16_t*)(ws + WS_VT); bf16_t* OZb = (bf16_t*)(ws + WS_OZ);
     const int lo = a.ph_lo, hi = a.ph_hi;
 #define IN(k) (lo <= (k) && (k) < hi)
-    volatile LAS unsigned* bst = (volatile LAS unsigned*)(lds + 131072 + 320);
+    volatile LAS unsigned* bst = (volatile LAS unsigned*)(lds + LDS_BYTES - 64);
     if (tid < 4) bst[tid] = 0u;
     __syncthreads();
     XcdBarrier xbar; xbar.bar = (unsigned*)(ws + WS_CTL); xbar.x = 0; xbar.st = bst;
@@ -625,7 +673,7 @@
             const int l = task / 96, n0 = (task % 96) * 32, kc = wave * 2 + (lane >> 5), n = n0 + (lane & 31);
             const float* W = a.ada_w + (size_t)l * D * 3072 + (size_t)(kc * 64) * 3072 + n;
             float a0 = 0.f, a1 = 0.f;
-#pragma unroll 16
+#pragma unroll
             for (int k = 0; k < 64; ++k) { const float wv = W[(size_t)k * 3072]; a0 += sc_l[kc * 64 + k] * wv; a1 += sc_l[D + kc * 64 + k] * wv; }
             red[(kc * 2 + 0) * 32 + (lane & 31)] = a0; red[(kc * 2 + 1) * 32 + (lane & 31)] = a1;
             __syncthreads();
@@ -635,6 +683,13 @@
                 MOD[(l * 2 + b) * 3072 + n0 + nn] = s + a.ada_b[l * 3072 + n0 + nn]; }
             __syncthreads();
         }
+        for (int i = gw * 64 + lane; i < 8 * 128 * 128 / 8; i += NGW * 64) {
+            const int e0 = 8 * i, t = (e0 >> 7) & 127, s0 = e0 & 127; const f32x4 p = *(const f32x4*)(a.sg_w + e0), q = *(const f32x4*)(a.sg_w + e0 + 4);
+            float e[8] = {p.x, p.y, p.z, p.w, q.x, q.y, q.z, q.w};
+#pragma unroll
+            for (int k = 0; k < 8; ++k) if (s0 + k > t) e[k] = 0.f;
+            u32x4 wv; wv.x = cvt_pk_bf16(e[0], e[1]); wv.y = cvt_pk_bf16(e[2], e[3]); wv.z = cvt_pk_bf16(e[4], e[5]); wv.w = cvt_pk_bf16(e[6], e[7]);
+            *(u32x4*)((bf16_t*)(ws + WS_WTR) + e0) = wv; }
         LAS float* scr = (LAS float*)(lds + wave * 16384);
         constexpr int I_AB = (D / 64) * (IN_AB / 32), I_OAB = (2048 / 64) * (D / 32), I_C = (D / 64) * (IN_C / 32), I_OC = (D / 64) * (D / 32);
         for (int it = gw; it < I_AB + I_OAB + I_C + I_OC; it += NGW) {
@@ -646,25 +701,39 @@
         }
     }
     SEAM(0);
-    if (IN(1)) rms_phase(a.x, a.ln_g, MOD, H0, gw, NGW, lane);
+    if (IN(1)) {
+        rms_phase(a.x, a.ln_g, MOD, H0, gw, NGW, lane);
+        for (int task = bx; task < IN_C / 16; task += G) {
+            LAS float* red = (LAS float*)lds; const int kc = tid >> 4, col = tid & 15, n = 16 * task + col;
+            const float* W = a.w_in_c + (size_t)(32 * kc) * IN_C + n; const float* s0 = MOD + 2 * 3072 + 32 * kc; const float* s1 = s0 + 3072;
+            float a0 = 0.f, a1 = 0.f;
+#pragma unroll
+            for (int k = 0; k < 32; ++k) { const float wv = W[(size_t)k * IN_C]; a0 += s0[k] * wv; a1 += s1[k] * wv; }
+            red[(kc * 2 + 0) * 16 + col] = a0; red[(kc * 2 + 1) * 16 + col] = a1;
+            __syncthreads();
+            if (tid < 32) { const int b = tid >> 4, cc = tid & 15; float sum = 0.f;
+#pragma unroll
+                for (int k = 0; k < 32; ++k) sum += red[(k * 2 + b) * 16 + cc];
+                SWp[b * 4096 + 16 * task + cc] = sum; }
+            __syncthreads();
+        }
+    }
     SEAM(1);
     if (IN(2)) { pg8::Sched2 S; S.init(H0, WAB, M, IN_AB, nullptr, nullptr, 0, 0, D, G, bx);
         pg8::EpiP1 E{Ub}; pg8::gemm_phase<pg8::EpiP1, true, true>(lds, S, E); }
     SEAM(2);
-    if (IN(3)) mixer_phase(lds, Ub, Gb, UZb, Vb, a.conv_w, a.sg_norm, a.sg_w, a.sg_b, Y, vcu, G);
+    if (IN(3)) mixer_phase(lds, Ub, Gb, UZb, Vb, a.conv_w, a.sg_norm, (const bf16_t*)(ws + WS_WTR), a.sg_b, Y, vcu, G);
     SEAM(3);
     if (IN(4)) { pg8::Sched2 S; S.init(Y, WOAB, M, D, nullptr, nullptr, 0, 0, 2048, G, bx);
-        pg8::EpiRes E{a.x, X1, MOD + 2048}; pg8::gemm_phase<pg8::EpiRes, true, true>(lds, S, E); }
-    SEAM(4);
-    if (IN(5)) rms_phase(X1, a.ln_g + D, MOD + 2 * 3072, H1, gw, NGW, lane);
-    SEAM(5);
+        pg8::EpiRes<true> E{a.x, X1, MOD + 2048, a.ln_g + D, MOD + 2 * 3072 + 1024, H1, SSQ}; pg8::gemm_phase<pg8::EpiRes<true>, true, true>(lds, S, E); }
+    if (IN(4) && IN(6)) xcd_barrier(xbar);
     if (IN(6)) { pg8::Sched2 S; S.init(H1, WC, M, 3072, WC + (size_t)3072 * D, H1, D, M, D, G, bx);
-        pg8::EpiP5 E{Qb, VTb, a.q_norm, a.k_norm}; pg8::gemm_phase<pg8::EpiP5, true, true>(lds, S, E); }
+        pg8::EpiP5 E{Qb, VTb, a.q_norm, a.k_norm, SSQ, SWp}; pg8::gemm_phase<pg8::EpiP5, true, true>(lds, S, E); }
     SEAM(6);
     if (IN(7)) attn_phase(lds, Qb, Kb, VTb, Zb, OZb, vcu, G);
     SEAM(7);
     if (IN(8)) { pg8::Sched2 S; S.init(OZb, WOC, M, D, nullptr, nullptr, 0, 0, D, G, bx);
-        pg8::EpiRes E{X1, a.out, MOD + 2 * 3072 + 2048}; pg8::gemm_phase<pg8::EpiRes, true, true>(lds, S, E); }
+        pg8::EpiRes<false> E{X1, a.out, MOD + 2 * 3072 + 2048, nullptr, nullptr, nullptr, nullptr}; pg8::gemm_phase<pg8::EpiRes<false>, true, true>(lds, S, E); }
 #undef IN
 #undef SEAM
 }
```

Result: faster. 613.4 us (-3.9%).
